# Kernel tuning notes

Hardware: AMD Instinct MI355X
Metric: run time of the kernel (lower is better)

Reference implementation:

```python
"""Two consecutive layers of a hybrid autoregressive decoder trunk with post-LN DeepNorm residuals.

Each layer:
  mixer sub-layer: one combined input projection of x (B, S, D) feeds two parallel causal token mixers
    A) stick-breaking attention: 8 heads x 128, no softmax, no positional encoding, strictly causal,
       swept in 128-query blocks
    B) chunked spatial gating unit (gMLP): 8 channel groups x 128, chunks of 128 positions,
       u * (W_s LN(v) + b) with a lower-triangular (diagonal included) 128x128 W_s per group
  each branch is projected to D_MODEL, merged with per-channel sigmoid gates computed from x,
  then a single output projection;  x <- LN(alpha * x + mixer(x))
  channel sub-layer: dense SwiGLU (even layers) or top-2-of-8 SwiGLU experts (odd layers);
  x <- LN(alpha * x + ffn(x))
Input x: (BATCH, SEQ, D_MODEL) float32.  Output: (BATCH, SEQ, D_MODEL).
"""
import jax
import jax.numpy as jnp
from jax import lax

D_MODEL = 2048
BATCH = 1
SEQ = 8192
DEPTH = 2

SB_HEADS = 8
SB_HEAD_DIM = 128
SB_WIDTH = SB_HEADS * SB_HEAD_DIM
SG_GROUPS = 8
SG_GROUP_DIM = 128
SG_WIDTH = SG_GROUPS * SG_GROUP_DIM
CHUNK = 128
Q_BLOCK = 128
N_BRANCH = 2
OFF_Q = 0
OFF_K = OFF_Q + SB_WIDTH
OFF_V = OFF_K + SB_WIDTH
OFF_U = OFF_V + SB_WIDTH
OFF_VG = OFF_U + SG_WIDTH
OFF_GATE = OFF_VG + SG_WIDTH
D_FF_DENSE = 5504
N_EXPERTS = 8
TOP_K = 2
D_FF_EXPERT = 7168
N_DENSE_LAYERS = (DEPTH + 1) // 2
N_MOE_LAYERS = DEPTH // 2
DEEPNORM_ALPHA = (2.0 * DEPTH) ** 0.25
DEEPNORM_BETA = (8.0 * DEPTH) ** -0.25
LN_EPS = 1e-5


def layer_norm(x, gain, bias):
    xf = x.astype(jnp.float32)
    mu = jnp.mean(xf, axis=-1, keepdims=True)
    var = jnp.mean(jnp.square(xf - mu), axis=-1, keepdims=True)
    y = (xf - mu) * lax.rsqrt(var + LN_EPS) * gain.astype(jnp.float32) + bias.astype(jnp.float32)
    return y.astype(x.dtype)


def stick_breaking_attention(q, k, v):
    B, S, H, Dh = q.shape
    n_blocks = S // Q_BLOCK
    scale = Dh ** -0.5
    key_pos = jnp.arange(S)

    def block(i):
        start = i * Q_BLOCK
        qb = lax.dynamic_slice_in_dim(q, start, Q_BLOCK, axis=1)
        z = jnp.einsum('bqhd,bkhd->bhqk', qb, k,
                       preferred_element_type=jnp.float32) * scale
        q_pos = start + jnp.arange(Q_BLOCK)
        before = key_pos[None, :] < q_pos[:, None]
        log_beta = jax.nn.log_sigmoid(z)
        log_keep = jnp.where(before, jax.nn.log_sigmoid(-z), 0.0)
        tail = lax.cumsum(log_keep, axis=3, reverse=True) - log_keep
        a = jnp.where(before, jnp.exp(log_beta + tail), 0.0)
        return jnp.einsum('bhqk,bkhd->bqhd', a.astype(v.dtype), v)

    out = lax.map(block, jnp.arange(n_blocks))
    return jnp.moveaxis(out, 0, 1).reshape(B, S, H * Dh)


def chunked_spatial_gating(u, v, sg_w, sg_b, ln_g, ln_b):
    B, S, G, Dg = v.shape
    v = layer_norm(v, ln_g.reshape(G, Dg), ln_b.reshape(G, Dg))
    vc = v.reshape(B, S // CHUNK, CHUNK, G, Dg)
    causal = jnp.tril(jnp.ones((CHUNK, CHUNK), dtype=bool))
    w = jnp.where(causal, sg_w, 0.0).astype(v.dtype)
    mixed = jnp.einsum('gts,bcsgd->bctgd', w, vc) + sg_b.T[None, None, :, :, None].astype(v.dtype)
    return (u * mixed.reshape(B, S, G, Dg)).reshape(B, S, G * Dg)


def hybrid_mixer(x, w_in, b_gate, sg_w, sg_b, sg_ln_g, sg_ln_b, w_branch_a, w_branch_b, w_out):
    B, S, D = x.shape
    proj = jnp.einsum('bsd,de->bse', x, w_in)
    q = proj[..., OFF_Q:OFF_K].reshape(B, S, SB_HEADS, SB_HEAD_DIM)
    k = proj[..., OFF_K:OFF_V].reshape(B, S, SB_HEADS, SB_HEAD_DIM)
    v = proj[..., OFF_V:OFF_U].reshape(B, S, SB_HEADS, SB_HEAD_DIM)
    u = jax.nn.gelu(proj[..., OFF_U:OFF_VG]).reshape(B, S, SG_GROUPS, SG_GROUP_DIM)
    vg = jax.nn.gelu(proj[..., OFF_VG:OFF_GATE]).reshape(B, S, SG_GROUPS, SG_GROUP_DIM)
    gates = jax.nn.sigmoid(proj[..., OFF_GATE:].reshape(B, S, N_BRANCH, D)
                           + b_gate.reshape(N_BRANCH, D))
    y_a = stick_breaking_attention(q, k, v) @ w_branch_a
    y_b = chunked_spatial_gating(u, vg, sg_w, sg_b, sg_ln_g, sg_ln_b) @ w_branch_b
    merged = gates[:, :, 0, :] * y_a + gates[:, :, 1, :] * y_b
    return merged @ w_out


def swiglu(x, w1, w3, w2):
    return (jax.nn.silu(x @ w1) * (x @ w3)) @ w2


def moe_swiglu(x, w_router, w1, w3, w2):
    logits = jnp.einsum('bsd,de->bse', x, w_router, preferred_element_type=jnp.float32)
    top_logits, top_idx = lax.top_k(logits, TOP_K)
    top_w = jax.nn.softmax(top_logits, axis=-1)
    combine = jnp.sum(jax.nn.one_hot(top_idx, N_EXPERTS, dtype=jnp.float32)
                      * top_w[..., None], axis=-2)
    y = jnp.zeros_like(x)
    for e in range(N_EXPERTS):
        y = y + combine[..., e:e + 1].astype(x.dtype) * swiglu(x, w1[e], w3[e], w2[e])
    return y


def setup_inputs(seed: int = 0) -> dict:
    key = jax.random.key(seed)
    ks = jax.random.split(key, 32)
    L, D = DEPTH, D_MODEL
    beta = DEEPNORM_BETA

    def nrm(k, shape, scale):
        return jax.random.normal(k, shape, jnp.float32) * scale

    x = nrm(ks[0], (BATCH, SEQ, D), 1.0)
    w_qk = nrm(ks[1], (L, D, 2 * SB_WIDTH), D ** -0.5)
    w_v = nrm(ks[2], (L, D, SB_WIDTH), beta * D ** -0.5)
    w_u = nrm(ks[3], (L, D, SG_WIDTH), beta * D ** -0.5)
    w_vg = nrm(ks[4], (L, D, SG_WIDTH), D ** -0.5)
    w_gt = nrm(ks[5], (L, D, N_BRANCH * D), D ** -0.5)
    w_in = jnp.concatenate([w_qk, w_v, w_u, w_vg, w_gt], axis=-1)
    b_gate = nrm(ks[6], (L, N_BRANCH * D), 0.02)
    sg_w = nrm(ks[7], (L, SG_GROUPS, CHUNK, CHUNK), CHUNK ** -0.5)
    sg_b = 1.0 + nrm(ks[8], (L, SG_GROUPS, CHUNK), 0.02)
    sg_ln_g = 1.0 + nrm(ks[9], (L, SG_WIDTH), 0.02)
    sg_ln_b = nrm(ks[10], (L, SG_WIDTH), 0.02)
    w_branch_a = nrm(ks[11], (L, SB_WIDTH, D), beta * SB_WIDTH ** -0.5)
    w_branch_b = nrm(ks[12], (L, SG_WIDTH, D), beta * SG_WIDTH ** -0.5)
    w_out = nrm(ks[13], (L, D, D), beta * D ** -0.5)
    ln1_g = 1.0 + nrm(ks[14], (L, D), 0.02)
    ln1_b = nrm(ks[15], (L, D), 0.02)
    ffn_w1 = nrm(ks[16], (N_DENSE_LAYERS, D, D_FF_DENSE), beta * D ** -0.5)
    ffn_w3 = nrm(ks[17], (N_DENSE_LAYERS, D, D_FF_DENSE), beta * D ** -0.5)
    ffn_w2 = nrm(ks[18], (N_DENSE_LAYERS, D_FF_DENSE, D), beta * D_FF_DENSE ** -0.5)
    moe_router = nrm(ks[19], (N_MOE_LAYERS, D, N_EXPERTS), D ** -0.5)
    moe_w1 = nrm(ks[20], (N_MOE_LAYERS, N_EXPERTS, D, D_FF_EXPERT), beta * D ** -0.5)
    moe_w3 = nrm(ks[21], (N_MOE_LAYERS, N_EXPERTS, D, D_FF_EXPERT), beta * D ** -0.5)
    moe_w2 = nrm(ks[22], (N_MOE_LAYERS, N_EXPERTS, D_FF_EXPERT, D), beta * D_FF_EXPERT ** -0.5)
    ln2_g = 1.0 + nrm(ks[23], (L, D), 0.02)
    ln2_b = nrm(ks[24], (L, D), 0.02)
    return {'x': x, 'w_in': w_in, 'b_gate': b_gate, 'sg_w': sg_w, 'sg_b': sg_b,
            'sg_ln_g': sg_ln_g, 'sg_ln_b': sg_ln_b, 'w_branch_a': w_branch_a,
            'w_branch_b': w_branch_b, 'w_out': w_out, 'ln1_g': ln1_g, 'ln1_b': ln1_b,
            'ffn_w1': ffn_w1, 'ffn_w3': ffn_w3, 'ffn_w2': ffn_w2, 'moe_router': moe_router,
            'moe_w1': moe_w1, 'moe_w3': moe_w3, 'moe_w2': moe_w2, 'ln2_g': ln2_g, 'ln2_b': ln2_b}


def reference(x, w_in, b_gate, sg_w, sg_b, sg_ln_g, sg_ln_b, w_branch_a, w_branch_b, w_out,
              ln1_g, ln1_b, ffn_w1, ffn_w3, ffn_w2, moe_router, moe_w1, moe_w3, moe_w2,
              ln2_g, ln2_b):
    for layer in range(DEPTH):
        mix = hybrid_mixer(x, w_in[layer], b_gate[layer], sg_w[layer], sg_b[layer],
                           sg_ln_g[layer], sg_ln_b[layer], w_branch_a[layer],
                           w_branch_b[layer], w_out[layer])
        x = layer_norm(DEEPNORM_ALPHA * x + mix, ln1_g[layer], ln1_b[layer])
        i = layer // 2
        if layer % 2 == 0:
            f = swiglu(x, ffn_w1[i], ffn_w3[i], ffn_w2[i])
        else:
            f = moe_swiglu(x, moe_router[i], moe_w1[i], moe_w3[i], moe_w2[i])
        x = layer_norm(DEEPNORM_ALPHA * x + f, ln2_g[layer], ln2_b[layer])
    return x
```

## Files before the change

kernel.hip:

```cpp
#define NEW_MASK 0x3FFFF
#include <hip/hip_runtime.h>
#include <cstdio>
#include <cstdint>

typedef unsigned short bf16;
constexpr int S = 8192, D = 2048, DIN = 9216, SBW = 1024, NH = 8, HD = 128, NG = 8;
constexpr int OFF_Q = 0, OFF_K = 1024, OFF_V = 2048, OFF_U = 3072, OFF_VG = 4096, OFF_GATE = 5120;
constexpr int FF_D = 5504, FF_E = 7168, NE = 8;
constexpr int MAXSLOT = 2 * S + NE * 256;
constexpr float ALPHA = 1.4142135623730951f;
constexpr float LN_EPS = 1e-5f;
constexpr float QSCALE = 0.08838834764831845f * 1.4426950408889634f;

__host__ __device__ __forceinline__ unsigned f2bf_u(float f) { unsigned u = __builtin_bit_cast(unsigned, f); return (u + 0x7fffu + ((u >> 16) & 1u)) >> 16; }
__host__ __device__ __forceinline__ bf16 f2bf(float f) { return (bf16)f2bf_u(f); }
__host__ __device__ __forceinline__ float bf2f(bf16 b) { return __builtin_bit_cast(float, ((unsigned)b) << 16); }
__host__ __device__ __forceinline__ unsigned pk2(float lo, float hi) { return f2bf_u(lo) | (f2bf_u(hi) << 16); }

constexpr size_t MiB = 1u << 20;
constexpr size_t WS_CTL = 0, CTL_ZERO_BYTES = 1 * MiB;
constexpr size_t WS_TINFO = 1 * MiB;
constexpr size_t WS_TW = WS_TINFO + (size_t)S * 16;
constexpr size_t WS_WIN = 2 * MiB;
constexpr size_t WS_WA = WS_WIN + 72 * MiB;
constexpr size_t WS_WB = WS_WA + 8 * MiB;
constexpr size_t WS_WOUT = WS_WB + 8 * MiB;
constexpr size_t WS_W13D = WS_WOUT + 16 * MiB;
constexpr size_t WS_W2D = WS_W13D + 43 * MiB;
constexpr size_t WS_W13E = WS_W2D + 22 * MiB;
constexpr size_t WS_W2E = WS_W13E + 448 * MiB;
constexpr size_t WS_XB = WS_W2E + 224 * MiB;
constexpr size_t WS_XC = WS_XB + 32 * MiB;
constexpr size_t WS_X1 = WS_XC + 64 * MiB;
constexpr size_t WS_X1B = WS_X1 + 64 * MiB;
constexpr size_t WS_Y = WS_X1B + 32 * MiB;
constexpr size_t WS_XG = WS_Y;
constexpr size_t WS_YS = WS_Y + 72 * MiB;
constexpr size_t WS_A = WS_YS + 144 * MiB;
constexpr size_t WS_P = WS_A;
constexpr size_t WS_AO = WS_P + 144 * MiB;
constexpr size_t WS_SO = WS_AO + 16 * MiB;
constexpr size_t WS_T = WS_SO + 16 * MiB;
constexpr size_t WS_MG = WS_T + 64 * MiB;
constexpr size_t WS_H = WS_A;
constexpr size_t WS_END = WS_A + 272 * MiB;
static_assert(WS_MG + 32 * MiB == WS_END && WS_END <= 1792 * MiB, "d_ws map");
constexpr int CW_TMO = 0, CW_CODE = 1;
constexpr int CW_CNT = 64;
constexpr int CW_BAR = 4096;
namespace mk {
#define LAS __attribute__((address_space(3)))
#define GAS __attribute__((address_space(1)))
typedef short bf16x8 __attribute__((ext_vector_type(8)));
typedef short s16x4 __attribute__((ext_vector_type(4)));
typedef float f32x2 __attribute__((ext_vector_type(2)));
typedef float f32x4 __attribute__((ext_vector_type(4)));
typedef float f32x16 __attribute__((ext_vector_type(16)));
typedef unsigned u32x2 __attribute__((ext_vector_type(2)));
typedef unsigned u32x4 __attribute__((ext_vector_type(4)));
typedef GAS unsigned gu32;

constexpr int NWAVES = 8, NTHREADS = 512;
struct Params { const float* in[21]; float* out; unsigned char* ws; int ph_lo, ph_hi, li, sub; };
static_assert(sizeof(Params) == 21 * 8 + 8 + 8 + 16, "Params has no holes");
constexpr int RING_BYTES = 131072;
constexpr int LDSCTL_OFF = RING_BYTES, MISC_OFF = LDSCTL_OFF + 320;
constexpr int LDS_BYTES = 147456;
#define RLX_AGENT __ATOMIC_RELAXED, __HIP_MEMORY_SCOPE_AGENT
#define LDS_WAIT() asm volatile("s_waitcnt lgkmcnt(0)" ::: "memory")
#define VM_WAIT() asm volatile("s_waitcnt vmcnt(0)" ::: "memory")
#define SBAR() __builtin_amdgcn_sched_barrier(0)

__device__ __forceinline__ unsigned cvt_pk_bf16(float lo, float hi) { unsigned r; asm volatile("v_cvt_pk_bf16_f32 %0, %1, %2" : "=v"(r) : "v"(lo), "v"(hi)); return r; }
__device__ __forceinline__ float fast_exp2(float x) { return __builtin_amdgcn_exp2f(x); }
__device__ __forceinline__ float fast_log2(float x) { return __builtin_amdgcn_logf(x); }
__device__ __forceinline__ float fast_rcp(float x) { return __builtin_amdgcn_rcpf(x); }
__device__ __forceinline__ float sigmoid_f(float x) { return fast_rcp(1.f + fast_exp2(-1.4426950408889634f * x)); }
__device__ __forceinline__ float gelu_tanh_f(float x) { const float y2 = 2.f * 0.7978845608028654f * 1.4426950408889634f * (x + 0.044715f * x * x * x); return x * fast_rcp(1.f + fast_exp2(-y2)); }

#define XB_TMO      128
#define XB_XCNT(j)  (256  + 64 * (j))
#define XB_XSUB(j)  (1280 + 64 * (j))
#define XB_XGEN(j)  (2304 + 64 * (j))
#define XB_TOP      3328
#define XB_TOPGEN   3392
#define XCD_BAR_WORDS 3456
#define XB_SPIN_CAP (1u << 22)
__device__ __forceinline__ unsigned xb_ld(unsigned* p)              { return __hip_atomic_load(p, __ATOMIC_RELAXED, __HIP_MEMORY_SCOPE_AGENT); }
__device__ __forceinline__ unsigned xb_add(unsigned* p, unsigned v) { return __hip_atomic_fetch_add(p, v, __ATOMIC_RELAXED, __HIP_MEMORY_SCOPE_AGENT); }
__device__ __forceinline__ unsigned xb_xcc_id() { return (unsigned)__builtin_amdgcn_s_getreg((3 << 11) | 20) & 0xFu; }
#define XB_SPIN(cond, bar) do { unsigned _sp = 0; while (cond) { __builtin_amdgcn_s_sleep(1); \
    if ((++_sp & 255u) == 0u) { if (xb_ld(&(bar)[XB_TMO])) break; if (_sp > XB_SPIN_CAP) { atomicAdd(&(bar)[XB_TMO], 1u); break; } } } } while (0)
struct XcdBarrier { unsigned* bar; unsigned x; volatile LAS unsigned* st; };
__device__ __forceinline__ XcdBarrier xcd_barrier_post(unsigned* bar, volatile LAS unsigned* st) {
    XcdBarrier b; b.bar = bar; b.x = xb_xcc_id(); b.st = st;
    if (threadIdx.x == 0) (void)xb_add(&bar[XB_XCNT(b.x)], 1u);
    return b;
}
__device__ __forceinline__ void xcd_barrier_complete(unsigned* bar, unsigned x, unsigned& nloc, unsigned& nx) {
    const unsigned G = gridDim.x * gridDim.y * gridDim.z;
    unsigned sum, cnt, mine, sp = 0u;
    for (;;) {
        sum = 0u; cnt = 0u; mine = 0u;
#pragma unroll
        for (unsigned j = 0; j < 16; ++j) { const unsigned c = xb_ld(&bar[XB_XCNT(j)]); sum += c; cnt += (c > 0u) ? 1u : 0u; mine = (j == x) ? c : mine; }
        if (sum == G) break;
        __builtin_amdgcn_s_sleep(1);
        if ((++sp & 255u) == 0u) { if (xb_ld(&bar[XB_TMO])) break; if (sp > XB_SPIN_CAP) { atomicAdd(&bar[XB_TMO], 1u); break; } }
    }
    nloc = mine > 0u ? mine : 1u; nx = cnt > 0u ? cnt : 1u;
}
__device__ __forceinline__ void xcd_barrier(const XcdBarrier& b) {
    asm volatile("s_waitcnt vmcnt(0)" ::: "memory");
    __syncthreads();
    if (threadIdx.x == 0) {
        unsigned* bar = b.bar;
        __builtin_amdgcn_s_waitcnt(0);
        unsigned nloc = b.st[0], nx = b.st[1];
        if (nloc == 0u) { xcd_barrier_complete(bar, b.x, nloc, nx); b.st[0] = nloc; b.st[1] = nx; }
        const unsigned old = xb_add(&bar[XB_XSUB(b.x)], 1u);
        const unsigned gen = old / nloc;
        if (old + 1u == (gen + 1u) * nloc) {
            __builtin_amdgcn_fence(__ATOMIC_RELEASE, "agent");
            asm volatile("s_waitcnt vmcnt(0)" ::: "memory");
            const unsigned og = xb_add(&bar[XB_TOP], 1u);
            const unsigned tg = og / nx;
            if (og + 1u == (tg + 1u) * nx) xb_add(&bar[XB_TOPGEN], 1u);
            else XB_SPIN(xb_ld(&bar[XB_TOPGEN]) == tg, bar);
            __builtin_amdgcn_fence(__ATOMIC_ACQUIRE, "agent");
            xb_add(&bar[XB_XGEN(b.x)], 1u);
            asm volatile("s_waitcnt vmcnt(0)" ::: "memory");
        } else {
            XB_SPIN(xb_ld(&bar[XB_XGEN(b.x)]) == gen, bar);
            __builtin_amdgcn_fence(__ATOMIC_ACQUIRE, "agent");
            asm volatile("s_waitcnt vmcnt(0)" ::: "memory");
        }
    }
    __syncthreads();
}

namespace pg8 {
constexpr int BM = 256, BK = 64, HALF = 128, HTB = HALF * BK * 2, STAGE_BYTES = 8 * HTB, NXCD = 8, WGM = 8;
__host__ __device__ __forceinline__ int lds_byte(int r, int c) { const int st = (r >> 4) * 2 + (c >> 5), rr = r & 15, cc = c & 31, ob = rr * 64 + cc * 2; return st * 1024 + (ob ^ (((ob >> 9) & 1) << 5)); }
__host__ __device__ __forceinline__ void stage_rc(int b, int& R, int& C) { const int st = b / 1024, sb = b % 1024, swz = sb ^ (((sb >> 9) & 1) << 5); R = (st >> 1) * 16 + swz / 64; C = (st & 1) * 32 + (swz % 64) / 2; }
__host__ __device__ __forceinline__ int perm32(int rho) { const int n = rho >> 4, i = rho & 15; return 8 * (i >> 2) + 4 * n + (i & 3); }

struct Unit { int pm, pn, kind, aux; const char* a; const char* b0; const char* b1; };
struct TileOrder {
    int nM, nN, nwg, G, c;
    __device__ __forceinline__ void init(int nM_, int nN_, int G_, int c_) { nM = nM_; nN = nN_; nwg = nM * nN; G = G_; c = c_; }
    __device__ __forceinline__ bool map(int i, int& pm, int& pn) const {
        const long L = (long)i * G + c; if (L >= nwg) return false;
        int wgid = (int)L; { const int q = nwg / NXCD, r = nwg % NXCD, xcd = wgid % NXCD, off = wgid / NXCD; wgid = (xcd < r ? xcd * (q + 1) : r * (q + 1) + (xcd - r) * q) + off; }
        const int nig = WGM * nN, gid = wgid / nig, fm = gid * WGM, gsz = (nM - fm) < WGM ? (nM - fm) : WGM;
        pm = fm + ((wgid % nig) % gsz); pn = (wgid % nig) / gsz; return true;
    }
};

template <class Epi, class Sched>
__device__ __forceinline__ void gemm_phase(LAS unsigned char* lds, const int lda, const int ldb, const int K, const Sched& S, const Epi& E) {
    const int tid = threadIdx.x, wid = __builtin_amdgcn_readfirstlane(tid >> 6), lane = tid & 63, wr = wid >> 2, wc = wid & 3, fr = lane & 15, fq = lane >> 4;
    const int nt = K / BK;
    unsigned voffA[2], voffB[2];
#pragma unroll
    for (int i = 0; i < 2; ++i) { int R, C; stage_rc(tid * 16 + i * 8192, R, C); const int Rb = Epi::PERM ? ((R & ~31) + perm32(R & 31)) : R;
        voffA[i] = (unsigned)(R * lda + C) * 2u; voffB[i] = (unsigned)(Rb * ldb + C) * 2u; }
    const size_t kstep = (size_t)(BK * 2);
    const size_t hstepA = (size_t)HALF * lda * 2;
    const unsigned ldsw = (unsigned)wid * 1024u;
    const int aoff = lds_byte(wr * 64 + fr, fq * 8), boff = lds_byte(wc * 32 + fr, fq * 8);
#define PG8_SA(b, h) (((b) * 2 + (h)) * HTB)
#define PG8_SB(b, h) ((4 + (b) * 2 + (h)) * HTB)
#define PG8_STAGE(bufoff, gbase, voff) do { _Pragma("unroll") for (int _i = 0; _i < 2; ++_i) \
        __builtin_amdgcn_global_load_lds((const unsigned*)((const char*)(gbase) + (voff)[_i]), (LAS unsigned*)(lds + (bufoff) + ldsw + _i * 8192), 16, 0, 0); } while (0)
#define PG8_LDA(dst, b, h) do { _Pragma("unroll") for (int m = 0; m < 4; ++m) _Pragma("unroll") for (int k = 0; k < 2; ++k) dst[m][k] = *(const LAS bf16x8*)(lds + PG8_SA(b, h) + aoff + m * 2048 + k * 1024); } while (0)
#define PG8_LDB(dst, b, h) do { _Pragma("unroll") for (int n = 0; n < 2; ++n) _Pragma("unroll") for (int k = 0; k < 2; ++k) dst[n][k] = *(const LAS bf16x8*)(lds + PG8_SB(b, h) + boff + n * 2048 + k * 1024); } while (0)
#define PG8_MMA(ai, bj, At, Bt) do { __builtin_amdgcn_s_setprio(1); _Pragma("unroll") for (int m = 0; m < 4; ++m) _Pragma("unroll") for (int n = 0; n < 2; ++n) _Pragma("unroll") for (int k = 0; k < 2; ++k) \
        acc[ai][bj][m][n] = __builtin_amdgcn_mfma_f32_16x16x32_bf16(Bt[n][k], At[m][k], acc[ai][bj][m][n], 0, 0, 0); __builtin_amdgcn_s_setprio(0); } while (0)
#define PG8_WAIT_V(n) asm volatile("s_waitcnt vmcnt(" #n ")" ::: "memory")
#define PG8_WAIT_L(n) asm volatile("s_waitcnt lgkmcnt(" #n ")" ::: "memory")
#define PG8_BAR __builtin_amdgcn_s_barrier()
#define PG8_SCHED __builtin_amdgcn_sched_barrier(0)
    Unit cur, nxt; int ui = 0;
    if (!S.next(0, cur)) return;
    f32x4 acc[2][2][4][2];
#pragma unroll
    for (int a = 0; a < 2; ++a)
#pragma unroll
        for (int b = 0; b < 2; ++b)
#pragma unroll
            for (int m = 0; m < 4; ++m)
#pragma unroll
                for (int n = 0; n < 2; ++n) acc[a][b][m][n] = (f32x4){0.f, 0.f, 0.f, 0.f};
    bf16x8 At[4][2], B0[2][2], B1[2][2];
    PG8_STAGE(PG8_SB(0, 0), cur.b0, voffB); PG8_STAGE(PG8_SB(0, 1), cur.b1, voffB); PG8_STAGE(PG8_SA(0, 0), cur.a, voffA); PG8_STAGE(PG8_SA(0, 1), cur.a + hstepA, voffA);
    if (wr == 1) PG8_BAR;
    PG8_WAIT_V(2); PG8_BAR;
    PG8_STAGE(PG8_SB(1, 0), cur.b0 + kstep, voffB); PG8_STAGE(PG8_SA(1, 0), cur.a + kstep, voffA); PG8_STAGE(PG8_SB(1, 1), cur.b1 + kstep, voffB);
    PG8_WAIT_V(6); PG8_BAR;
    for (;;) {
        const bool has_next = S.next(ui + 1, nxt);
        const char* nA = has_next ? nxt.a : cur.a; const char* nB0 = has_next ? nxt.b0 : cur.b0; const char* nB1 = has_next ? nxt.b1 : cur.b1;
        for (int t = 0; t < nt; t += 2) {
            const bool last = (t == nt - 2);
            const char* a1 = cur.a + (size_t)(t + 1) * kstep;
            const char* a2 = last ? nA : cur.a + (size_t)(t + 2) * kstep;
            const char* b2_0 = last ? nB0 : cur.b0 + (size_t)(t + 2) * kstep; const char* b2_1 = last ? nB1 : cur.b1 + (size_t)(t + 2) * kstep;
            const char* a3 = a2 + kstep; const char* b3_0 = b2_0 + kstep; const char* b3_1 = b2_1 + kstep;
            PG8_LDB(B0, 0, 0); PG8_LDB(B1, 0, 1); PG8_SCHED; PG8_LDA(At, 0, 0); PG8_STAGE(PG8_SA(1, 1), a1 + hstepA, voffA);
            PG8_WAIT_V(8); PG8_WAIT_L(0); PG8_BAR; PG8_MMA(0, 0, At, B0); PG8_MMA(0, 1, At, B1); PG8_BAR; PG8_SCHED;
            PG8_LDA(At, 0, 1); PG8_STAGE(PG8_SB(0, 0), b2_0, voffB); PG8_STAGE(PG8_SB(0, 1), b2_1, voffB); PG8_STAGE(PG8_SA(0, 0), a2, voffA);
            PG8_WAIT_V(8); PG8_WAIT_L(0); PG8_BAR; PG8_MMA(1, 0, At, B0); PG8_MMA(1, 1, At, B1); PG8_BAR; PG8_SCHED;
            PG8_LDB(B0, 1, 0); PG8_LDB(B1, 1, 1); PG8_SCHED; PG8_LDA(At, 1, 0); PG8_STAGE(PG8_SA(0, 1), a2 + hstepA, voffA);
            PG8_WAIT_V(8); PG8_WAIT_L(0); PG8_BAR; PG8_MMA(0, 0, At, B0); PG8_MMA(0, 1, At, B1); PG8_BAR; PG8_SCHED;
            PG8_LDA(At, 1, 1); PG8_STAGE(PG8_SB(1, 0), b3_0, voffB); PG8_STAGE(PG8_SB(1, 1), b3_1, voffB); PG8_STAGE(PG8_SA(1, 0), a3, voffA);
            PG8_WAIT_V(8); PG8_WAIT_L(0); PG8_BAR; PG8_MMA(1, 0, At, B0); PG8_MMA(1, 1, At, B1); PG8_BAR; PG8_SCHED;
        }
        if (wr == 0) PG8_BAR;
        E(acc, cur, wr, wc, fr, fq);
        if (!has_next) break;
#pragma unroll
        for (int a = 0; a < 2; ++a)
#pragma unroll
            for (int b = 0; b < 2; ++b)
#pragma unroll
                for (int m = 0; m < 4; ++m)
#pragma unroll
                    for (int n = 0; n < 2; ++n) acc[a][b][m][n] = (f32x4){0.f, 0.f, 0.f, 0.f};
        cur = nxt; ++ui;
        if (wr == 1) PG8_BAR;
    }
    PG8_WAIT_V(0);
    PG8_BAR;
#undef PG8_SA
#undef PG8_SB
#undef PG8_STAGE
#undef PG8_LDA
#undef PG8_LDB
#undef PG8_MMA
#undef PG8_WAIT_V
#undef PG8_WAIT_L
#undef PG8_BAR
#undef PG8_SCHED
}
}

namespace pg8 {
struct SchedPlain {
    TileOrder T; const char* A; const char* Bt; size_t tstepA, tstepB, hstepB;
    __device__ __forceinline__ void init(const bf16* A_, int lda, const bf16* Bt_, int ldb, int M, int N, int G, int c) {
        T.init(M / BM, N / BM, G, c); A = (const char*)A_; Bt = (const char*)Bt_; tstepA = (size_t)BM * lda * 2; tstepB = (size_t)BM * ldb * 2; hstepB = (size_t)HALF * ldb * 2; }
    __device__ __forceinline__ bool next(int i, Unit& u) const {
        int pm, pn; if (!T.map(i, pm, pn)) return false;
        u.pm = pm; u.pn = pn; u.kind = 0; u.aux = 0; u.a = A + (size_t)pm * tstepA; u.b0 = Bt + (size_t)pn * tstepB; u.b1 = u.b0 + hstepB; return true; }
};
struct SchedTwoSeg {
    TileOrder T; const char* A0; const char* A1; const char* B0t; const char* B1t; size_t tstepA, tstepB, hstepB;
    __device__ __forceinline__ void init(const bf16* A0_, const bf16* A1_, int lda, const bf16* B0_, const bf16* B1_, int ldb, int M, int N, int G, int c) {
        T.init(M / BM, N / BM, G, c); A0 = (const char*)A0_; A1 = (const char*)A1_; B0t = (const char*)B0_; B1t = (const char*)B1_; tstepA = (size_t)BM * lda * 2; tstepB = (size_t)BM * ldb * 2; hstepB = (size_t)HALF * ldb * 2; }
    __device__ __forceinline__ bool next(int i, Unit& u) const {
        int pm, pn; if (!T.map(i >> 1, pm, pn)) return false;
        const int seg = i & 1; u.pm = pm; u.pn = pn; u.kind = seg; u.aux = 0;
        u.a = (seg ? A1 : A0) + (size_t)pm * tstepA; u.b0 = (seg ? B1t : B0t) + (size_t)pn * tstepB; u.b1 = u.b0 + hstepB; return true; }
};
struct SchedMoe {
    TileOrder T; const char* A; const char* Bt; size_t tstepA, tstepB, hstepB, estepB; const volatile LAS int* pp;
    __device__ __forceinline__ void init(const bf16* A_, int lda, const bf16* Bt_, int ldb, int N, const volatile LAS int* pp_, int G, int c) {
        pp = pp_; const int np = pp[NE]; T.init(np, N / BM, G, c); A = (const char*)A_; Bt = (const char*)Bt_;
        tstepA = (size_t)BM * lda * 2; tstepB = (size_t)BM * ldb * 2; hstepB = (size_t)HALF * ldb * 2; estepB = (size_t)N * ldb * 2; }
    __device__ __forceinline__ bool next(int i, Unit& u) const {
        int pm, pn; if (!T.map(i, pm, pn)) return false;
        int e = 0;
#pragma unroll
        for (int j = 1; j < NE; ++j) e += (pm >= pp[j]) ? 1 : 0;
        u.pm = pm; u.pn = pn; u.kind = 0; u.aux = e; u.a = A + (size_t)pm * tstepA; u.b0 = Bt + (size_t)e * estepB + (size_t)pn * tstepB; u.b1 = u.b0 + hstepB; return true; }
};

typedef const f32x4 (&AccRef)[2][2][4][2];
struct EpiProj {
    static constexpr bool PERM = true;
    bf16* P; const float* bgate;
    __device__ __forceinline__ void operator()(AccRef acc, const Unit& u, int wr, int wc, int fr, int fq) const {
        const int row0 = u.pm * BM + wr * 64 + fr, col0 = u.pn * BM + wc * 32 + 8 * fq;
        const int mode = u.pn < 4 ? 0 : (u.pn < 12 ? 1 : (u.pn < 20 ? 2 : 3));
        f32x4 bv[2][2];
#pragma unroll
        for (int bj = 0; bj < 2; ++bj)
#pragma unroll
            for (int n = 0; n < 2; ++n) bv[bj][n] = (mode == 3) ? *(const f32x4*)(bgate + (col0 - OFF_GATE) + bj * HALF + 4 * n) : (f32x4){0.f, 0.f, 0.f, 0.f};
#pragma unroll
        for (int ai = 0; ai < 2; ++ai)
#pragma unroll
            for (int m = 0; m < 4; ++m) { bf16* rowp = P + (size_t)(row0 + ai * HALF + m * 16) * DIN + col0;
#pragma unroll
                for (int bj = 0; bj < 2; ++bj) { f32x4 v0 = acc[ai][bj][m][0], v1 = acc[ai][bj][m][1];
                    if (mode == 0) { v0 = v0 * QSCALE; v1 = v1 * QSCALE; }
                    else if (mode == 2) {
#pragma unroll
                        for (int j = 0; j < 4; ++j) { v0[j] = gelu_tanh_f(v0[j]); v1[j] = gelu_tanh_f(v1[j]); } }
                    else if (mode == 3) { v0 = v0 + bv[bj][0]; v1 = v1 + bv[bj][1];
#pragma unroll
                        for (int j = 0; j < 4; ++j) { v0[j] = sigmoid_f(v0[j]); v1[j] = sigmoid_f(v1[j]); } }
                    u32x4 w; w.x = cvt_pk_bf16(v0[0], v0[1]); w.y = cvt_pk_bf16(v0[2], v0[3]); w.z = cvt_pk_bf16(v1[0], v1[1]); w.w = cvt_pk_bf16(v1[2], v1[3]);
                    *(u32x4*)(rowp + bj * HALF) = w; } }
    }
};
__device__ __forceinline__ f32x4 bf4_to_f32(u32x2 w) { f32x4 r; r[0] = __builtin_bit_cast(float, w.x << 16); r[1] = __builtin_bit_cast(float, w.x & 0xffff0000u); r[2] = __builtin_bit_cast(float, w.y << 16); r[3] = __builtin_bit_cast(float, w.y & 0xffff0000u); return r; }
struct EpiBranch {
    static constexpr bool PERM = false;
    float* T; bf16* MG; const bf16* P;
    __device__ __forceinline__ void operator()(AccRef acc, const Unit& u, int wr, int wc, int fr, int fq) const {
        const int row0 = u.pm * BM + wr * 64 + fr, col0 = u.pn * BM + wc * 32 + 4 * fq;
        const int goff = OFF_GATE + (u.kind ? D : 0);
#pragma unroll
        for (int ai = 0; ai < 2; ++ai)
#pragma unroll
            for (int m = 0; m < 4; ++m) { const size_t row = (size_t)(row0 + ai * HALF + m * 16);
#pragma unroll
                for (int bj = 0; bj < 2; ++bj)
#pragma unroll
                    for (int n = 0; n < 2; ++n) { const int col = col0 + bj * HALF + n * 16;
                        const f32x4 g = bf4_to_f32(*(const u32x2*)(P + row * DIN + goff + col));
                        if (u.kind == 0) { *(f32x4*)(T + row * D + col) = g * acc[ai][bj][m][n]; }
                        else { const f32x4 t = *(const f32x4*)(T + row * D + col); const f32x4 o = t + g * acc[ai][bj][m][n];
                            u32x2 w; w.x = cvt_pk_bf16(o[0], o[1]); w.y = cvt_pk_bf16(o[2], o[3]); *(u32x2*)(MG + row * D + col) = w; } } }
    }
};
struct EpiResid {
    static constexpr bool PERM = false;
    float* Y; const float* X;
    __device__ __forceinline__ void operator()(AccRef acc, const Unit& u, int wr, int wc, int fr, int fq) const {
        const int row0 = u.pm * BM + wr * 64 + fr, col0 = u.pn * BM + wc * 32 + 4 * fq;
#pragma unroll
        for (int ai = 0; ai < 2; ++ai)
#pragma unroll
            for (int m = 0; m < 4; ++m) { const size_t off = (size_t)(row0 + ai * HALF + m * 16) * D + col0;
#pragma unroll
                for (int bj = 0; bj < 2; ++bj)
#pragma unroll
                    for (int n = 0; n < 2; ++n) { f32x4 o = acc[ai][bj][m][n];
                        if (X) { const f32x4 x = *(const f32x4*)(X + off + bj * HALF + n * 16); o = o + x * ALPHA; }
                        *(f32x4*)(Y + off + bj * HALF + n * 16) = o; } }
    }
};
struct EpiSwiGlu {
    static constexpr bool PERM = true;
    bf16* H; long ldh;
    __device__ __forceinline__ void operator()(AccRef acc, const Unit& u, int wr, int wc, int fr, int fq) const {
        const int row0 = u.pm * BM + wr * 64 + fr, col0 = u.pn * HALF + wc * 32 + 8 * fq;
#pragma unroll
        for (int ai = 0; ai < 2; ++ai)
#pragma unroll
            for (int m = 0; m < 4; ++m) { bf16* rowp = H + (size_t)(row0 + ai * HALF + m * 16) * ldh + col0;
                f32x4 o[2];
#pragma unroll
                for (int n = 0; n < 2; ++n) { const f32x4 a = acc[ai][0][m][n], b = acc[ai][1][m][n];
#pragma unroll
                    for (int j = 0; j < 4; ++j) o[n][j] = a[j] * sigmoid_f(a[j]) * b[j]; }
                u32x4 w; w.x = cvt_pk_bf16(o[0][0], o[0][1]); w.y = cvt_pk_bf16(o[0][2], o[0][3]); w.z = cvt_pk_bf16(o[1][0], o[1][1]); w.w = cvt_pk_bf16(o[1][2], o[1][3]);
                *(u32x4*)rowp = w; }
    }
};
}

struct Frame {
    LAS unsigned char* lds;
    volatile LAS unsigned* MISC;
    gu32* ctl;
    int tid, lane, wave, vcu, G;
};
__device__ __forceinline__ float wave_sum(float v) {
#pragma unroll
    for (int o = 1; o < 64; o <<= 1) v += __shfl_xor(v, o);
    return v;
}
__device__ __forceinline__ void cvt_tile(const float* __restrict__ W, int ldw, bf16* __restrict__ WT, int ldt, int k0, int n0, int rs, int ro, LAS unsigned char* scr, int lane) {
    const int kq = lane & 3, nq = lane >> 2;
    const float* src = W + (size_t)(k0 + kq) * ldw + n0 + 4 * nq;
    f32x4 v[16];
#pragma unroll
    for (int j = 0; j < 16; ++j) v[j] = *(const f32x4*)(src + (size_t)(4 * j) * ldw);
#pragma unroll
    for (int j = 0; j < 16; ++j) {
        const int k = 4 * j + kq;
        const unsigned w01 = cvt_pk_bf16(v[j][0], v[j][1]), w23 = cvt_pk_bf16(v[j][2], v[j][3]);
        const int cb = (((k >> 3) ^ (nq & 7)) << 4) | ((k & 7) << 1);
        LAS unsigned char* p = scr + (4 * nq) * 128 + cb;
        *(LAS unsigned short*)(p) = (unsigned short)(w01 & 0xffffu);
        *(LAS unsigned short*)(p + 128) = (unsigned short)(w01 >> 16);
        *(LAS unsigned short*)(p + 256) = (unsigned short)(w23 & 0xffffu);
        *(LAS unsigned short*)(p + 384) = (unsigned short)(w23 >> 16);
    }
    LDS_WAIT(); asm volatile("" ::: "memory");
    const int c = lane & 7;
#pragma unroll
    for (int r = 0; r < 8; ++r) {
        const int n = (lane >> 3) + 8 * r;
        const u32x4 o = *(const LAS u32x4*)(scr + n * 128 + ((c ^ ((n >> 2) & 7)) << 4));
        const int ng = n0 + n, drow = (ng >> 7) * rs + (ng & 127) + ro;
        *(u32x4*)(WT + (size_t)drow * ldt + k0 + 8 * c) = o;
    }
    LDS_WAIT(); asm volatile("" ::: "memory");
}
struct CvtSeg { const float* W; bf16* WT; int K, N, rs, ro; };
__device__ __forceinline__ void p0_convert(Frame& F, const Params& p) {
    unsigned char* ws = p.ws;
    LAS unsigned char* scr = F.lds + F.wave * 8192;
    const int gw = F.vcu * NWAVES + F.wave, NGW = F.G * NWAVES;
    constexpr int NSEG = 2 + 2 + 2 + 2 + 3 + 3;
    for (int sgi = 0; sgi < NSEG; ++sgi) {
        const float* W; bf16* WT; int K, N, rs = 128, ro = 0, reps = 1; size_t wstep = 0, tstep = 0;
        if (sgi < 2)       { W = p.in[1] + (size_t)sgi * D * DIN; WT = (bf16*)(ws + WS_WIN) + (size_t)sgi * DIN * D; K = D; N = DIN; }
        else if (sgi < 4)  { W = p.in[7] + (size_t)(sgi - 2) * SBW * D; WT = (bf16*)(ws + WS_WA) + (size_t)(sgi - 2) * D * SBW; K = SBW; N = D; }
        else if (sgi < 6)  { W = p.in[8] + (size_t)(sgi - 4) * SBW * D; WT = (bf16*)(ws + WS_WB) + (size_t)(sgi - 4) * D * SBW; K = SBW; N = D; }
        else if (sgi < 8)  { W = p.in[9] + (size_t)(sgi - 6) * D * D; WT = (bf16*)(ws + WS_WOUT) + (size_t)(sgi - 6) * D * D; K = D; N = D; }
        else if (sgi == 8) { W = p.in[12]; WT = (bf16*)(ws + WS_W13D); K = D; N = FF_D; rs = 256; ro = 0; }
        else if (sgi == 9) { W = p.in[13]; WT = (bf16*)(ws + WS_W13D); K = D; N = FF_D; rs = 256; ro = 128; }
        else if (sgi == 10){ W = p.in[14]; WT = (bf16*)(ws + WS_W2D); K = FF_D; N = D; }
        else if (sgi == 11){ W = p.in[16]; WT = (bf16*)(ws + WS_W13E); K = D; N = FF_E; rs = 256; ro = 0; reps = NE; wstep = (size_t)D * FF_E; tstep = (size_t)2 * FF_E * D; }
        else if (sgi == 12){ W = p.in[17]; WT = (bf16*)(ws + WS_W13E); K = D; N = FF_E; rs = 256; ro = 128; reps = NE; wstep = (size_t)D * FF_E; tstep = (size_t)2 * FF_E * D; }
        else               { W = p.in[18]; WT = (bf16*)(ws + WS_W2E); K = FF_E; N = D; reps = NE; wstep = (size_t)FF_E * D; tstep = (size_t)D * FF_E; }
        const int ntn = N / 64, ntk = K / 64, per = ntn * ntk, tot = per * reps;
        for (int it = gw; it < tot; it += NGW) {
            const int rep = it / per, r = it - rep * per, kt = r / ntn, nti = r - kt * ntn;
            cvt_tile(W + (size_t)rep * wstep, N, WT + (size_t)rep * tstep, K, kt * 64, nti * 64, rs, ro, scr, F.lane);
        }
    }
    { const f32x4* x = (const f32x4*)p.in[0]; u32x2* o = (u32x2*)(ws + WS_XB); const size_t n4 = (size_t)S * D / 4;
        for (size_t i = (size_t)blockIdx.x * NTHREADS + F.tid; i < n4; i += (size_t)F.G * NTHREADS) { const f32x4 v = x[i]; u32x2 w; w.x = cvt_pk_bf16(v[0], v[1]); w.y = cvt_pk_bf16(v[2], v[3]); o[i] = w; } }
}

namespace att {
#define KSWZ(row, colB) ((row) * 256 + ((colB) ^ (((row) & 7) << 4)))
__device__ __forceinline__ int crow(int r, int hi) { return (r & 3) + 8 * (r >> 2) + 4 * hi; }
__device__ __forceinline__ int v_st(int k, int c) { const int kk = (k & ~0xC) | ((k & 4) << 1) | ((k & 8) >> 1); return ((kk >> 3) * 4 + (c >> 5)) * 512 + ((kk & 7) * 32 + (c & 31)) * 2; }
__device__ __forceinline__ int v_rd_base(int lane) { return ((lane & 3) << 3) | (((lane >> 2) & 3) << 6) | (((lane >> 4) & 1) << 5) | (((lane >> 5) & 1) << 8); }
constexpr int v_rd_off(int d0, int ks, int half) { return d0 * 512 + ks * 4096 + half * 2048; }
template <int OFF> __device__ __forceinline__ s16x4 tr_read(int vb) {
    s16x4 r; asm volatile("ds_read_b64_tr_b16 %0, %1 offset:%2" : "=&v"(r) : "v"(vb), "i"(OFF) : "memory"); return r;
}
template <int D0> __device__ __forceinline__ void pv_one(f32x16& od, int vb, bf16x8 pa0, bf16x8 pa1, bf16x8 pa2, bf16x8 pa3) {
    const s16x4 l0 = tr_read<v_rd_off(D0, 0, 0)>(vb), h0 = tr_read<v_rd_off(D0, 0, 1)>(vb), l1 = tr_read<v_rd_off(D0, 1, 0)>(vb), h1 = tr_read<v_rd_off(D0, 1, 1)>(vb);
    const s16x4 l2 = tr_read<v_rd_off(D0, 2, 0)>(vb), h2 = tr_read<v_rd_off(D0, 2, 1)>(vb), l3 = tr_read<v_rd_off(D0, 3, 0)>(vb), h3 = tr_read<v_rd_off(D0, 3, 1)>(vb);
    asm volatile("s_waitcnt lgkmcnt(0)" ::: "memory"); SBAR();
#define PK(L, H) (bf16x8){L[0], L[1], L[2], L[3], H[0], H[1], H[2], H[3]}
    od = __builtin_amdgcn_mfma_f32_32x32x16_bf16(pa0, PK(l0, h0), od, 0, 0, 0);
    od = __builtin_amdgcn_mfma_f32_32x32x16_bf16(pa1, PK(l1, h1), od, 0, 0, 0);
    od = __builtin_amdgcn_mfma_f32_32x32x16_bf16(pa2, PK(l2, h2), od, 0, 0, 0);
    od = __builtin_amdgcn_mfma_f32_32x32x16_bf16(pa3, PK(l3, h3), od, 0, 0, 0);
#undef PK
}
__device__ __forceinline__ void qkt(f32x16& p0, f32x16& p1, const LAS unsigned char* Ks, const bf16x8* qr, int r32, int hi) {
    p0 = f32x16{}; p1 = f32x16{};
#pragma unroll
    for (int d0 = 0; d0 < 8; ++d0) { const int cb = (d0 * 16 + hi * 8) * 2;
        const bf16x8 b0 = *(const LAS bf16x8*)(Ks + KSWZ(r32, cb));
        const bf16x8 b1 = *(const LAS bf16x8*)(Ks + KSWZ(32 + r32, cb));
        p0 = __builtin_amdgcn_mfma_f32_32x32x16_bf16(b0, qr[d0], p0, 0, 0, 0);
        p1 = __builtin_amdgcn_mfma_f32_32x32x16_bf16(b1, qr[d0], p1, 0, 0, 0); }
}
__device__ __forceinline__ void stick_tile(f32x16& p0, f32x16& p1, float& Rm, int hi, bf16x8& pa0, bf16x8& pa1, bf16x8& pa2, bf16x8& pa3) {
    float I[8][4];
#pragma unroll
    for (int g = 0; g < 8; ++g) {
#pragma unroll
        for (int e = 3; e >= 0; --e) {
            const float z = (g < 4) ? p0[4 * g + e] : p1[4 * (g - 4) + e];
            const float sp = fast_log2(1.f + fast_exp2(fminf(z, 126.f)));
            I[g][e] = (e == 3) ? sp : I[g][e + 1] + sp;
        }
    }
    float IS[9];
    IS[8] = hi ? 0.f : Rm;
#pragma unroll
    for (int g = 7; g >= 0; --g) IS[g] = IS[g + 1] + I[g][0];
    float TB[8];
#pragma unroll
    for (int g = 0; g < 8; ++g) {
        const auto rr = __builtin_amdgcn_permlane32_swap(__float_as_uint(IS[g]), __float_as_uint(IS[g + 1]), false, false);
        const float sel = hi ? __uint_as_float(rr[0]) : __uint_as_float(rr[1]);
        TB[g] = IS[g + 1] + sel;
    }
    { const auto rr = __builtin_amdgcn_permlane32_swap(__float_as_uint(IS[0]), __float_as_uint(IS[0]), false, false);
      const float other = hi ? __uint_as_float(rr[0]) : __uint_as_float(rr[1]);
      Rm = IS[0] + other; }
#pragma unroll
    for (int g = 0; g < 8; ++g)
#pragma unroll
        for (int e = 0; e < 4; ++e) {
            const float z = (g < 4) ? p0[4 * g + e] : p1[4 * (g - 4) + e];
            const float a = fast_exp2(z - (TB[g] + I[g][e]));
            if (g < 4) p0[4 * g + e] = a; else p1[4 * (g - 4) + e] = a;
        }
#define PK4(P, BASE, OUT) do { unsigned a0 = cvt_pk_bf16(P[BASE + 0], P[BASE + 1]), a1 = cvt_pk_bf16(P[BASE + 2], P[BASE + 3]);   \
    unsigned b0 = cvt_pk_bf16(P[BASE + 4], P[BASE + 5]), b1 = cvt_pk_bf16(P[BASE + 6], P[BASE + 7]);                              \
    auto r0 = __builtin_amdgcn_permlane32_swap(a0, b0, false, false); auto r1 = __builtin_amdgcn_permlane32_swap(a1, b1, false, false); \
    u32x4 w = {r0[0], r1[0], r0[1], r1[1]}; OUT = __builtin_bit_cast(bf16x8, w); } while (0)
    PK4(p0, 0, pa0); PK4(p0, 8, pa1); PK4(p1, 0, pa2); PK4(p1, 8, pa3);
#undef PK4
}
constexpr int SHM_V = 16384, SHM_K = 16384;
__device__ __forceinline__ void attn_unit(const bf16* __restrict__ P, bf16* __restrict__ AO, int h, int qb, LAS unsigned char* lds, int tid, int wid, int lane) {
    const int r32 = lane & 31, hi = lane >> 5;
    LAS unsigned char* V_lds = lds; LAS unsigned char* K_lds = lds + 2 * SHM_V;
    const int t0 = qb * 256 + wid * 32;
    bf16x8 qr[8];
    { const bf16* Qw = P + (size_t)(t0 + r32) * DIN + OFF_Q + h * HD + hi * 8;
#pragma unroll
      for (int d0 = 0; d0 < 8; ++d0) qr[d0] = *(const bf16x8*)(Qw + d0 * 16); }
    const int sr = tid >> 4, sc = (tid & 15) * 8, vst0 = v_st(sr, sc), vst1 = v_st(32 + sr, sc);
    const int vb0 = (int)(unsigned)(uintptr_t)V_lds + v_rd_base(lane);
    const bf16* Kg = P + OFF_K + h * HD + sc; const bf16* Vg = P + OFF_V + h * HD + sc;
    bf16x8 vs0, vs1, ks0, ks1;
#define SLOAD(k0) do { vs0 = *(const bf16x8*)(Vg + (size_t)((k0) + sr) * DIN); vs1 = *(const bf16x8*)(Vg + (size_t)((k0) + 32 + sr) * DIN); \
    ks0 = *(const bf16x8*)(Kg + (size_t)((k0) + sr) * DIN); ks1 = *(const bf16x8*)(Kg + (size_t)((k0) + 32 + sr) * DIN); } while (0)
#define SWRITE(b) do { *(LAS bf16x8*)(V_lds + (b) * SHM_V + vst0) = vs0; *(LAS bf16x8*)(V_lds + (b) * SHM_V + vst1) = vs1; const int kc = sc * 2; \
    *(LAS bf16x8*)(K_lds + (b) * SHM_K + KSWZ(sr, kc)) = ks0; *(LAS bf16x8*)(K_lds + (b) * SHM_K + KSWZ(32 + sr, kc)) = ks1; } while (0)
    f32x16 o[4] = {};
    float Rm = 0.f; bool wdone = false;
    volatile LAS unsigned* flg = (volatile LAS unsigned*)(lds + 2 * SHM_V + 2 * SHM_K);
    const int jtop = 4 * qb + 3, jw = 4 * qb + (wid >> 1);
    SLOAD(jtop * 64); VM_WAIT(); SWRITE(0); __syncthreads();
    for (int j = jtop; j >= 0; --j) {
        const int buf = (jtop - j) & 1;
        if (j > 0) SLOAD((j - 1) * 64);
        if (j <= jw) {
            f32x16 p0, p1;
            qkt(p0, p1, K_lds + buf * SHM_K, qr, r32, hi);
            if (j == jw) {
                const int t = t0 + r32, kb = j * 64;
#pragma unroll
                for (int r = 0; r < 16; ++r) { if (kb + crow(r, hi) >= t) p0[r] = -1e30f; if (kb + 32 + crow(r, hi) >= t) p1[r] = -1e30f; }
            }
            bf16x8 pa0, pa1, pa2, pa3;
            stick_tile(p0, p1, Rm, hi, pa0, pa1, pa2, pa3);
            wdone = __all(Rm > 152.f);
            const int vb = vb0 + buf * SHM_V;
            pv_one<0>(o[0], vb, pa0, pa1, pa2, pa3); pv_one<1>(o[1], vb, pa0, pa1, pa2, pa3); pv_one<2>(o[2], vb, pa0, pa1, pa2, pa3); pv_one<3>(o[3], vb, pa0, pa1, pa2, pa3);
        }
        if (j > 0) { VM_WAIT(); SWRITE(buf ^ 1); }
        if (lane == 0) flg[(j & 1) * 8 + wid] = (j <= jw && wdone) ? 1u : 0u;
        __syncthreads();
        { unsigned all = 1u;
#pragma unroll
          for (int w = 0; w < NWAVES; ++w) all &= flg[(j & 1) * 8 + w];
          if (all) break; }
    }
    bf16* Ow = AO + (size_t)t0 * SBW + h * HD;
#pragma unroll
    for (int r = 0; r < 16; ++r) { const int orow = crow(r, hi);
#pragma unroll
        for (int d0 = 0; d0 < 4; ++d0) Ow[(size_t)orow * SBW + d0 * 32 + r32] = f2bf(o[d0][r]); }
#undef SLOAD
#undef SWRITE
}
__device__ __forceinline__ void sgu_unit(const bf16* __restrict__ P, bf16* __restrict__ SO, const float* __restrict__ sgw, const float* __restrict__ sgb, const float* __restrict__ lng, const float* __restrict__ lnb,
                                         int c, int g, LAS unsigned char* lds, int tid, int wid, int lane) {
    const int r32 = lane & 31, hi = lane >> 5;
    {
        const int s = tid >> 2, qd = tid & 3;
        const bf16* src = P + (size_t)(c * 128 + s) * DIN + OFF_VG + g * 128 + qd * 32;
        float x[32];
#pragma unroll
        for (int i = 0; i < 4; ++i) { const u32x4 w = *(const u32x4*)(src + 8 * i);
#pragma unroll
            for (int j = 0; j < 4; ++j) { x[8 * i + 2 * j] = __builtin_bit_cast(float, w[j] << 16); x[8 * i + 2 * j + 1] = __builtin_bit_cast(float, w[j] & 0xffff0000u); } }
        float sm = 0.f;
#pragma unroll
        for (int i = 0; i < 32; ++i) sm += x[i];
        sm += __shfl_xor(sm, 1); sm += __shfl_xor(sm, 2);
        const float mu = sm * (1.f / 128.f);
        float q = 0.f;
#pragma unroll
        for (int i = 0; i < 32; ++i) { x[i] -= mu; q += x[i] * x[i]; }
        q += __shfl_xor(q, 1); q += __shfl_xor(q, 2);
        const float rstd = rsqrtf(q * (1.f / 128.f) + LN_EPS);
        const float* gg = lng + g * 128 + qd * 32; const float* bb = lnb + g * 128 + qd * 32;
#pragma unroll
        for (int i = 0; i < 4; ++i) { u32x4 w;
#pragma unroll
            for (int j = 0; j < 4; ++j) { const int ch = 8 * i + 2 * j; w[j] = cvt_pk_bf16(x[ch] * rstd * gg[ch] + bb[ch], x[ch + 1] * rstd * gg[ch + 1] + bb[ch + 1]); }
            *(LAS u32x4*)(lds + (s >> 6) * SHM_V + v_st(s & 63, qd * 32 + 8 * i)) = w; }
    }
    __syncthreads();
    const int tb = wid >> 1, dh = wid & 1;
    f32x16 o[2] = {};
    const int vb0 = (int)(unsigned)(uintptr_t)lds + v_rd_base(lane);
    const int t = 32 * tb + r32;
    const float* wrow = sgw + ((size_t)g * 128 + t) * 128;
#pragma unroll
    for (int kt = 0; kt < 2; ++kt) {
        if (64 * kt <= 32 * tb + 31) {
            bf16x8 pa[4];
#pragma unroll
            for (int ks = 0; ks < 4; ++ks) { const int s0 = 64 * kt + 16 * ks + 8 * hi;
                const f32x4 w0 = *(const f32x4*)(wrow + s0), w1 = *(const f32x4*)(wrow + s0 + 4);
                u32x4 w; w.x = cvt_pk_bf16(s0 + 0 <= t ? w0[0] : 0.f, s0 + 1 <= t ? w0[1] : 0.f); w.y = cvt_pk_bf16(s0 + 2 <= t ? w0[2] : 0.f, s0 + 3 <= t ? w0[3] : 0.f);
                w.z = cvt_pk_bf16(s0 + 4 <= t ? w1[0] : 0.f, s0 + 5 <= t ? w1[1] : 0.f); w.w = cvt_pk_bf16(s0 + 6 <= t ? w1[2] : 0.f, s0 + 7 <= t ? w1[3] : 0.f);
                pa[ks] = __builtin_bit_cast(bf16x8, w); }
            const int vb = vb0 + kt * SHM_V;
            if (dh == 0) { pv_one<0>(o[0], vb, pa[0], pa[1], pa[2], pa[3]); pv_one<1>(o[1], vb, pa[0], pa[1], pa[2], pa[3]); }
            else         { pv_one<2>(o[0], vb, pa[0], pa[1], pa[2], pa[3]); pv_one<3>(o[1], vb, pa[0], pa[1], pa[2], pa[3]); }
        }
    }
#pragma unroll
    for (int r = 0; r < 16; ++r) { const int tt = 32 * tb + crow(r, hi); const float bt = sgb[g * 128 + tt]; const size_t row = (size_t)(c * 128 + tt);
#pragma unroll
        for (int i = 0; i < 2; ++i) { const int d = 64 * dh + 32 * i + r32;
            const float u = bf2f(P[row * DIN + OFF_U + g * 128 + d]);
            SO[row * SBW + g * 128 + d] = f2bf(u * (o[i][r] + bt)); } }
    __syncthreads();
}
}

template <int MODE, bool ROUTE>
__device__ __forceinline__ void ln_phase(Frame& F, const float* __restrict__ Y, const float* __restrict__ X1, const float* __restrict__ YS, const int* __restrict__ tinfo, const float* __restrict__ tw,
                                         const float* __restrict__ g, const float* __restrict__ b, float* __restrict__ XF, bf16* __restrict__ XBo, const float* __restrict__ Wr, int* cnt, int* tinfo_o, float* tw_o) {
    const int gw = F.vcu * NWAVES + F.wave, NGW = F.G * NWAVES, lane = F.lane;
    for (int row = gw; row < S; row += NGW) {
        f32x4 v[8];
        if (MODE == 1) {
            const int e0 = tinfo[row * 4 + 0], p0 = tinfo[row * 4 + 1], e1 = tinfo[row * 4 + 2], p1 = tinfo[row * 4 + 3];
            const int r0 = 256 * (int)F.MISC[16 + e0] + p0, r1 = 256 * (int)F.MISC[16 + e1] + p1;
            const float w0 = tw[row * 2], w1 = tw[row * 2 + 1];
            const f32x4* x = (const f32x4*)(X1 + (size_t)row * D); const f32x4* y0 = (const f32x4*)(YS + (size_t)r0 * D); const f32x4* y1 = (const f32x4*)(YS + (size_t)r1 * D);
#pragma unroll
            for (int j = 0; j < 8; ++j) v[j] = x[lane + 64 * j] * ALPHA + (y0[lane + 64 * j] * w0 + y1[lane + 64 * j] * w1);
        } else {
            const f32x4* y = (const f32x4*)(Y + (size_t)row * D);
#pragma unroll
            for (int j = 0; j < 8; ++j) v[j] = y[lane + 64 * j];
        }
        float s = 0.f;
#pragma unroll
        for (int j = 0; j < 8; ++j) s += (v[j][0] + v[j][1]) + (v[j][2] + v[j][3]);
        const float mu = wave_sum(s) * (1.f / D);
        float q = 0.f;
#pragma unroll
        for (int j = 0; j < 8; ++j) { v[j] = v[j] - mu; q += (v[j][0] * v[j][0] + v[j][1] * v[j][1]) + (v[j][2] * v[j][2] + v[j][3] * v[j][3]); }
        const float rstd = rsqrtf(wave_sum(q) * (1.f / D) + LN_EPS);
#pragma unroll
        for (int j = 0; j < 8; ++j) { const f32x4 gg = ((const f32x4*)g)[lane + 64 * j], bb = ((const f32x4*)b)[lane + 64 * j];
            v[j] = v[j] * rstd * gg + bb;
            if (XF) ((f32x4*)(XF + (size_t)row * D))[lane + 64 * j] = v[j];
            if (XBo) { u32x2 w; w.x = cvt_pk_bf16(v[j][0], v[j][1]); w.y = cvt_pk_bf16(v[j][2], v[j][3]); ((u32x2*)(XBo + (size_t)row * D))[lane + 64 * j] = w; } }
        if (ROUTE) {
            float acc[NE];
#pragma unroll
            for (int e = 0; e < NE; ++e) acc[e] = 0.f;
#pragma unroll
            for (int j = 0; j < 8; ++j)
#pragma unroll
                for (int i = 0; i < 4; ++i) { const int d = 4 * (lane + 64 * j) + i; const float xv = v[j][i];
                    const f32x4 w0 = *(const f32x4*)(Wr + (size_t)d * NE), w1 = *(const f32x4*)(Wr + (size_t)d * NE + 4);
                    acc[0] = fmaf(xv, w0[0], acc[0]); acc[1] = fmaf(xv, w0[1], acc[1]); acc[2] = fmaf(xv, w0[2], acc[2]); acc[3] = fmaf(xv, w0[3], acc[3]);
                    acc[4] = fmaf(xv, w1[0], acc[4]); acc[5] = fmaf(xv, w1[1], acc[5]); acc[6] = fmaf(xv, w1[2], acc[6]); acc[7] = fmaf(xv, w1[3], acc[7]); }
#pragma unroll
            for (int e = 0; e < NE; ++e) acc[e] = wave_sum(acc[e]);
            if (lane == 0) {
                int i0 = 0; float l0 = acc[0];
#pragma unroll
                for (int e = 1; e < NE; ++e) if (acc[e] > l0) { l0 = acc[e]; i0 = e; }
                int i1 = -1; float l1 = -3.4e38f;
#pragma unroll
                for (int e = 0; e < NE; ++e) if (e != i0 && acc[e] > l1) { l1 = acc[e]; i1 = e; }
                const float e1 = expf(l1 - l0), w0 = 1.f / (1.f + e1), w1 = e1 / (1.f + e1);
                const int p0 = atomicAdd(&cnt[i0], 1), p1 = atomicAdd(&cnt[i1], 1);
                tinfo_o[row * 4 + 0] = i0; tinfo_o[row * 4 + 1] = p0; tinfo_o[row * 4 + 2] = i1; tinfo_o[row * 4 + 3] = p1;
                tw_o[row * 2] = w0; tw_o[row * 2 + 1] = w1;
            }
        }
    }
}
__device__ __forceinline__ void moe_table(Frame& F, const int* cnt) {
    if (F.tid == 0) { int acc = 0;
        for (int e = 0; e < NE; ++e) { F.MISC[16 + e] = (unsigned)acc; acc += (__hip_atomic_load(cnt + e, RLX_AGENT) + 255) / 256; }
        F.MISC[16 + NE] = (unsigned)acc; }
    __syncthreads();
}
__device__ __forceinline__ void gather_phase(Frame& F, const bf16* __restrict__ X1B, const int* __restrict__ tinfo, bf16* __restrict__ XG) {
    const int gw = F.vcu * NWAVES + F.wave, NGW = F.G * NWAVES, lane = F.lane;
    for (int it = gw; it < 2 * S; it += NGW) {
        const int t = it >> 1, k = it & 1;
        const int e = tinfo[t * 4 + 2 * k], pos = tinfo[t * 4 + 2 * k + 1];
        const int row = 256 * (int)F.MISC[16 + e] + pos;
        const u32x4* src = (const u32x4*)(X1B + (size_t)t * D); u32x4* dst = (u32x4*)(XG + (size_t)row * D);
#pragma unroll
        for (int j = 0; j < 4; ++j) dst[lane + 64 * j] = src[lane + 64 * j];
    }
}

constexpr int N_PHASES = 18;
__global__ void __launch_bounds__(NTHREADS, 2) mega(Params p) {
    extern __shared__ __attribute__((aligned(16))) unsigned char lds_raw[];
    Frame F;
    F.lds = (LAS unsigned char*)lds_raw;
    F.MISC = (volatile LAS unsigned*)(F.lds + MISC_OFF);
    F.tid = threadIdx.x; F.lane = F.tid & 63; F.wave = __builtin_amdgcn_readfirstlane(F.tid >> 6);
    F.G = gridDim.x; { const int bx = blockIdx.x; F.vcu = (F.G % 8 == 0) ? (bx % 8) * (F.G / 8) + bx / 8 : bx; }
    unsigned char* ws = p.ws;
    F.ctl = (gu32*)(ws + WS_CTL);
    for (int u = F.tid; u < (LDS_BYTES - LDSCTL_OFF) / 4; u += NTHREADS) ((LAS unsigned*)(F.lds + LDSCTL_OFF))[u] = 0u;
    __syncthreads();
    const int lo = p.ph_lo, hi = p.ph_hi;
    XcdBarrier bar; bar.bar = (unsigned*)(ws + WS_CTL) + CW_BAR + p.li * XCD_BAR_WORDS; bar.x = 0; bar.st = nullptr;
    if (hi - lo > 1) bar = xcd_barrier_post((unsigned*)(ws + WS_CTL) + CW_BAR + p.li * XCD_BAR_WORDS, F.MISC + 8);
#ifndef PH_ENABLE
#define PH_ENABLE 0x3FFFFu
#endif
#define IN(k) ((((unsigned)PH_ENABLE >> ((k) % 32)) & 1u) && lo <= (k) && (k) < hi)
#define SEAM(k) do { if (IN(k) && IN((k) + 1)) xcd_barrier(bar); } while (0)

    int* cnt = (int*)(ws + WS_CTL) + CW_CNT; int* tinfo = (int*)(ws + WS_TINFO); float* tw = (float*)(ws + WS_TW);
    bf16* XB = (bf16*)(ws + WS_XB); float* XC = (float*)(ws + WS_XC); float* X1 = (float*)(ws + WS_X1); bf16* X1B = (bf16*)(ws + WS_X1B);
    float* Y = (float*)(ws + WS_Y); bf16* XG = (bf16*)(ws + WS_XG); float* YS = (float*)(ws + WS_YS);
    bf16* P = (bf16*)(ws + WS_P); bf16* AO = (bf16*)(ws + WS_AO); bf16* SO = (bf16*)(ws + WS_SO); float* T = (float*)(ws + WS_T); bf16* MG = (bf16*)(ws + WS_MG);
    bf16* H = (bf16*)(ws + WS_H);
    const int bx = (int)blockIdx.x;

    if (IN(0)) { p0_convert(F, p); } SEAM(0);

#define COMMON_PHASES(layer) do { \
        const int pb = 1 + 8 * layer; \
        const float* xres = layer == 0 ? p.in[0] : XC; \
        if (IN(pb + 0)) { \
            pg8::SchedPlain Sc; Sc.init(XB, D, (const bf16*)(ws + WS_WIN) + (size_t)layer * DIN * D, D, S, DIN, F.G, bx); \
            pg8::EpiProj E{P, p.in[2] + layer * 2 * D}; \
            pg8::gemm_phase<pg8::EpiProj, pg8::SchedPlain>(F.lds, D, D, D, Sc, E); \
        } SEAM(pb + 0); \
        if (IN(pb + 1)) { \
            if (p.sub & 1) for (int u = F.vcu; u < NH * (S / 256); u += F.G) att::attn_unit(P, AO, u / (S / 256), u % (S / 256), F.lds, F.tid, F.wave, F.lane); \
            if (p.sub & 2) for (int u = F.vcu; u < (S / 128) * NG; u += F.G) \
                att::sgu_unit(P, SO, p.in[3] + (size_t)layer * NG * 128 * 128, p.in[4] + layer * NG * 128, p.in[5] + layer * SBW, p.in[6] + layer * SBW, u >> 3, u & 7, F.lds, F.tid, F.wave, F.lane); \
        } SEAM(pb + 1); \
        if (IN(pb + 2)) { \
            pg8::SchedTwoSeg Sc; Sc.init(AO, SO, SBW, (const bf16*)(ws + WS_WA) + (size_t)layer * D * SBW, (const bf16*)(ws + WS_WB) + (size_t)layer * D * SBW, SBW, S, D, F.G, bx); \
            pg8::EpiBranch E{T, MG, P}; \
            pg8::gemm_phase<pg8::EpiBranch, pg8::SchedTwoSeg>(F.lds, SBW, SBW, SBW, Sc, E); \
        } SEAM(pb + 2); \
        if (IN(pb + 3)) { \
            pg8::SchedPlain Sc; Sc.init(MG, D, (const bf16*)(ws + WS_WOUT) + (size_t)layer * D * D, D, S, D, F.G, bx); \
            pg8::EpiResid E{Y, xres}; \
            pg8::gemm_phase<pg8::EpiResid, pg8::SchedPlain>(F.lds, D, D, D, Sc, E); \
        } SEAM(pb + 3); \
    } while (0)
    COMMON_PHASES(0);

            if (IN(5)) { ln_phase<0, false>(F, Y, nullptr, nullptr, nullptr, nullptr, p.in[10], p.in[11], X1, X1B, nullptr, nullptr, nullptr, nullptr); } SEAM(5);
            if (IN(6)) {
                pg8::SchedPlain Sc; Sc.init(X1B, D, (const bf16*)(ws + WS_W13D), D, S, 2 * FF_D, F.G, bx);
                pg8::EpiSwiGlu E{H, FF_D};
                pg8::gemm_phase<pg8::EpiSwiGlu, pg8::SchedPlain>(F.lds, D, D, D, Sc, E);
            } SEAM(6);
            if (IN(7)) {
                pg8::SchedPlain Sc; Sc.init(H, FF_D, (const bf16*)(ws + WS_W2D), FF_D, S, D, F.G, bx);
                pg8::EpiResid E{Y, X1};
                pg8::gemm_phase<pg8::EpiResid, pg8::SchedPlain>(F.lds, FF_D, FF_D, FF_D, Sc, E);
            } SEAM(7);
            if (IN(8)) { ln_phase<0, false>(F, Y, nullptr, nullptr, nullptr, nullptr, p.in[19], p.in[20], XC, XB, nullptr, nullptr, nullptr, nullptr); } SEAM(8);
    COMMON_PHASES(1);

            if (IN(13)) { ln_phase<0, true>(F, Y, nullptr, nullptr, nullptr, nullptr, p.in[10] + D, p.in[11] + D, X1, X1B, p.in[15], cnt, tinfo, tw); } SEAM(13);
            if (IN(14)) { moe_table(F, cnt); gather_phase(F, X1B, tinfo, XG); } SEAM(14);
            if (IN(15)) {
                moe_table(F, cnt);
                pg8::SchedMoe Sc; Sc.init(XG, D, (const bf16*)(ws + WS_W13E), D, 2 * FF_E, (const volatile LAS int*)(F.MISC + 16), F.G, bx);
                pg8::EpiSwiGlu E{H, FF_E};
                pg8::gemm_phase<pg8::EpiSwiGlu, pg8::SchedMoe>(F.lds, D, D, D, Sc, E);
            } SEAM(15);
            if (IN(16)) {
                moe_table(F, cnt);
                pg8::SchedMoe Sc; Sc.init(H, FF_E, (const bf16*)(ws + WS_W2E), FF_E, D, (const volatile LAS int*)(F.MISC + 16), F.G, bx);
                pg8::EpiResid E{YS, nullptr};
                pg8::gemm_phase<pg8::EpiResid, pg8::SchedMoe>(F.lds, FF_E, FF_E, FF_E, Sc, E);
            } SEAM(16);
            if (IN(17)) { moe_table(F, cnt); ln_phase<1, false>(F, nullptr, X1, YS, tinfo, tw, p.in[19] + D, p.in[20] + D, p.out, nullptr, nullptr, nullptr, nullptr, nullptr); }
#undef COMMON_PHASES
#undef IN
#undef SEAM
}
}

#ifndef NEW_MASK
#define NEW_MASK 0x3FFFFu
#endif
#ifndef NEW_ATT
#define NEW_ATT 1
#endif
#ifndef NEW_SGU
#define NEW_SGU 1
#endif
#ifndef FUSE
#define FUSE 1
#endif
extern "C" void kernel_launch(void* const* d_in, const int* in_sizes, int n_in, void* d_out, int out_size, void* d_ws, size_t ws_size, hipStream_t stream) {
    static int grid = 0;
    if (grid == 0) {
        if (n_in != 21 || ws_size < WS_END) { fprintf(stderr, "kernel_launch: unexpected n_in %d / ws %zu (need %zu)\n", n_in, ws_size, (size_t)WS_END); grid = -1; return; }
        int dev = 0, cus = 0, per_cu = 0;
        if (hipGetDevice(&dev) != hipSuccess || hipDeviceGetAttribute(&cus, hipDeviceAttributeMultiprocessorCount, dev) != hipSuccess) { grid = -1; return; }
        if (hipFuncSetAttribute((const void*)mk::mega, hipFuncAttributeMaxDynamicSharedMemorySize, mk::LDS_BYTES) != hipSuccess) { fprintf(stderr, "kernel_launch: hipFuncSetAttribute failed\n"); grid = -1; return; }
        if (hipOccupancyMaxActiveBlocksPerMultiprocessor(&per_cu, (const void*)mk::mega, mk::NTHREADS, mk::LDS_BYTES) != hipSuccess || per_cu < 1) { fprintf(stderr, "kernel_launch: occupancy query says %d\n", per_cu); }
        (void)hipGetLastError();
        grid = cus;
    }
    if (grid < 0) return;
    char* ws = (char*)d_ws;
    (void)hipMemsetAsync(ws + WS_CTL, 0, CTL_ZERO_BYTES, stream);
    mk::Params prm{};
    for (int i = 0; i < 21; ++i) prm.in[i] = (const float*)d_in[i];
    prm.out = (float*)d_out; prm.ws = (unsigned char*)d_ws; prm.sub = (NEW_ATT ? 1 : 0) | (NEW_SGU ? 2 : 0);
    const unsigned mask = NEW_MASK;
#if NEW_MASK != 0x3FFFFu || !NEW_ATT || !NEW_SGU
    const float* x_in = (const float*)d_in[0];
    const float* w_in = (const float*)d_in[1];   const float* b_gate = (const float*)d_in[2];
    const float* sg_w = (const float*)d_in[3];   const float* sg_b = (const float*)d_in[4];
    const float* sg_ln_g = (const float*)d_in[5]; const float* sg_ln_b = (const float*)d_in[6];
    const float* w_a = (const float*)d_in[7];    const float* w_b = (const float*)d_in[8];   const float* w_out = (const float*)d_in[9];
    const float* ln1_g = (const float*)d_in[10]; const float* ln1_b = (const float*)d_in[11];
    const float* ffn_w1 = (const float*)d_in[12]; const float* ffn_w3 = (const float*)d_in[13]; const float* ffn_w2 = (const float*)d_in[14];
    const float* moe_router = (const float*)d_in[15];
    const float* moe_w1 = (const float*)d_in[16]; const float* moe_w3 = (const float*)d_in[17]; const float* moe_w2 = (const float*)d_in[18];
    const float* ln2_g = (const float*)d_in[19]; const float* ln2_b = (const float*)d_in[20];
    float* out = (float*)d_out;
    int* cnt = (int*)(ws + WS_CTL) + CW_CNT; int* tinfo = (int*)(ws + WS_TINFO); float* tw = (float*)(ws + WS_TW);
    bf16* XB = (bf16*)(ws + WS_XB); float* XC = (float*)(ws + WS_XC); float* X1 = (float*)(ws + WS_X1); bf16* X1B = (bf16*)(ws + WS_X1B);
    float* Y = (float*)(ws + WS_Y); bf16* XG = (bf16*)(ws + WS_XG); float* YS = (float*)(ws + WS_YS);
    bf16* P = (bf16*)(ws + WS_P); bf16* AO = (bf16*)(ws + WS_AO); bf16* SO = (bf16*)(ws + WS_SO); float* T = (float*)(ws + WS_T); bf16* MG = (bf16*)(ws + WS_MG);
    bf16* H = (bf16*)(ws + WS_H); float* LNV = T;
    const dim3 blk(256);
#endif
    int li = 0;
    for (int ph = 0; ph < mk::N_PHASES;) {
        if (mask & (1u << ph)) {
            int hi = ph + 1;
            if (FUSE) while (hi < mk::N_PHASES && (mask & (1u << hi)) && !(((hi - 1) == 2 || (hi - 1) == 10) && !(NEW_ATT && NEW_SGU))) ++hi;
            prm.ph_lo = ph; prm.ph_hi = hi; prm.li = li++;
            hipLaunchKernelGGL(mk::mega, dim3(grid), dim3(mk::NTHREADS), mk::LDS_BYTES, stream, prm);
#if NEW_MASK != 0x3FFFFu || !NEW_ATT || !NEW_SGU
            if (ph <= 2 && 2 < hi) { if (!NEW_ATT) hipLaunchKernelGGL(nv::attn, dim3(S * NH / 4), blk, 0, stream, P, AO);
                if (!NEW_SGU) { hipLaunchKernelGGL(nv::sgu_ln, dim3(S * NG / 4), blk, 0, stream, P, sg_ln_g, sg_ln_b, LNV); hipLaunchKernelGGL(nv::sgu_mix, dim3(64 * NG), blk, 0, stream, P, LNV, sg_w, sg_b, SO); } }
            if (ph <= 10 && 10 < hi) { if (!NEW_ATT) hipLaunchKernelGGL(nv::attn, dim3(S * NH / 4), blk, 0, stream, P, AO);
                if (!NEW_SGU) { hipLaunchKernelGGL(nv::sgu_ln, dim3(S * NG / 4), blk, 0, stream, P, sg_ln_g + SBW, sg_ln_b + SBW, LNV); hipLaunchKernelGGL(nv::sgu_mix, dim3(64 * NG), blk, 0, stream, P, LNV, sg_w + (size_t)NG * 128 * 128, sg_b + NG * 128, SO); } }
#endif
            ph = hi; continue;
        }
#if NEW_MASK != 0x3FFFFu || !NEW_ATT || !NEW_SGU
        const int layer = ph >= 9 ? 1 : 0; const int k = ph == 0 ? -1 : (ph - 1) % 8 + (ph >= 14 ? 8 : 0);
        const float* xres = layer == 0 ? x_in : XC;
        if (ph == 0) hipLaunchKernelGGL(nv::cvt_bf16, dim3(2048), blk, 0, stream, x_in, XB, (size_t)S * D / 4);
        else if (ph == 1 || ph == 9) hipLaunchKernelGGL((nv::gemm<bf16, nv::EpiProj, false>), dim3(DIN / 64, S / 64), blk, 0, stream, XB, nullptr, w_in + (size_t)layer * D * DIN, nullptr, D, 0, DIN, S, DIN, D, nv::EpiProj{P, b_gate + layer * 2 * D});
        else if (ph == 2 || ph == 10) { hipLaunchKernelGGL(nv::attn, dim3(S * NH / 4), blk, 0, stream, P, AO);
            hipLaunchKernelGGL(nv::sgu_ln, dim3(S * NG / 4), blk, 0, stream, P, sg_ln_g + layer * SBW, sg_ln_b + layer * SBW, LNV);
            hipLaunchKernelGGL(nv::sgu_mix, dim3(64 * NG), blk, 0, stream, P, LNV, sg_w + (size_t)layer * NG * 128 * 128, sg_b + layer * NG * 128, SO); }
        else if (ph == 3 || ph == 11) { hipLaunchKernelGGL((nv::gemm<bf16, nv::EpiGateA, false>), dim3(D / 64, S / 64), blk, 0, stream, AO, nullptr, w_a + (size_t)layer * SBW * D, nullptr, SBW, 0, D, S, D, SBW, nv::EpiGateA{T, P});
            hipLaunchKernelGGL((nv::gemm<bf16, nv::EpiGateB, false>), dim3(D / 64, S / 64), blk, 0, stream, SO, nullptr, w_b + (size_t)layer * SBW * D, nullptr, SBW, 0, D, S, D, SBW, nv::EpiGateB{T, P, MG}); }
        else if (ph == 4 || ph == 12) hipLaunchKernelGGL((nv::gemm<bf16, nv::EpiResid, false>), dim3(D / 64, S / 64), blk, 0, stream, MG, nullptr, w_out + (size_t)layer * D * D, nullptr, D, 0, D, S, D, D, nv::EpiResid{Y, xres});
        else if (ph == 5) hipLaunchKernelGGL(nv::ln_rows, dim3(S / 4), blk, 0, stream, Y, nullptr, nullptr, nullptr, nullptr, nullptr, ln1_g, ln1_b, X1, X1B);
        else if (ph == 6) hipLaunchKernelGGL((nv::gemm<bf16, nv::EpiSwiGlu, true>), dim3(FF_D / 64, S / 64), blk, 0, stream, X1B, nullptr, ffn_w1, ffn_w3, D, 0, FF_D, S, FF_D, D, nv::EpiSwiGlu{H, FF_D});
        else if (ph == 7) hipLaunchKernelGGL((nv::gemm<bf16, nv::EpiResid, false>), dim3(D / 64, S / 64), blk, 0, stream, H, nullptr, ffn_w2, nullptr, FF_D, 0, D, S, D, FF_D, nv::EpiResid{Y, X1});
        else if (ph == 8) hipLaunchKernelGGL(nv::ln_rows, dim3(S / 4), blk, 0, stream, Y, nullptr, nullptr, nullptr, nullptr, nullptr, ln2_g, ln2_b, XC, XB);
        else if (ph == 13) { hipLaunchKernelGGL(nv::ln_rows, dim3(S / 4), blk, 0, stream, Y, nullptr, nullptr, nullptr, nullptr, nullptr, ln1_g + D, ln1_b + D, X1, X1B);
            hipLaunchKernelGGL(nv::moe_route, dim3(S / 4), blk, 0, stream, X1, moe_router, cnt, tinfo, tw); }
        else if (ph == 14) hipLaunchKernelGGL(nv::moe_gather, dim3(S * 2 / 4), blk, 0, stream, X1B, tinfo, cnt, XG);
        else if (ph == 15) { for (int e = 0; e < NE; ++e) hipLaunchKernelGGL((nv::gemm<bf16, nv::EpiSwiGlu, true>), dim3(FF_E / 64, S / 64), blk, 0, stream, XG, cnt, moe_w1 + (size_t)e * D * FF_E, moe_w3 + (size_t)e * D * FF_E, D, e, FF_E, S, FF_E, D, nv::EpiSwiGlu{H, FF_E}); }
        else if (ph == 16) { for (int e = 0; e < NE; ++e) hipLaunchKernelGGL((nv::gemm<bf16, nv::EpiStoreF, false>), dim3(D / 64, S / 64), blk, 0, stream, H, cnt, moe_w2 + (size_t)e * FF_E * D, nullptr, FF_E, e, D, S, D, FF_E, nv::EpiStoreF{YS, D}); }
        else if (ph == 17) hipLaunchKernelGGL(nv::ln_rows, dim3(S / 4), blk, 0, stream, nullptr, X1, YS, tinfo, tw, cnt, ln2_g + D, ln2_b + D, out, nullptr);
        (void)k;
#endif
        ++ph;
    }
}
```

Measured before the change: 3.683 ms.

## Scatter MoE tokens in router LN and split-K the tail of expert down-projection

The router layer-norm now writes each token's bf16 activations straight into per-expert regions of a new gather buffer, which removes the separate gather phase and its grid barrier. The MoE up-projection now addresses A through per-expert strides. The MoE down-projection schedules full-K tiles for as many panels as fill whole waves, then splits the remaining panels four ways along K into a separate partial-sum buffer that the final layer-norm adds back. This targets the wave-quantisation tail in the down GEMM, at the cost of extra fp32 partial traffic and a larger workspace.

```diff
diff --git a/kernel.hip b/kernel.hip
--- a/kernel.hip
+++ b/kernel.hip
@@ -34,7 +34,7 @@
 constexpr size_t WS_X1 = WS_XC + 64 * MiB;
 constexpr size_t WS_X1B = WS_X1 + 64 * MiB;
 constexpr size_t WS_Y = WS_X1B + 32 * MiB;
-constexpr size_t WS_XG = WS_Y;
+constexpr size_t WS_YS2 = WS_Y;
 constexpr size_t WS_YS = WS_Y + 72 * MiB;
 constexpr size_t WS_A = WS_YS + 144 * MiB;
 constexpr size_t WS_P = WS_A;
@@ -44,7 +44,9 @@
 constexpr size_t WS_MG = WS_T + 64 * MiB;
 constexpr size_t WS_H = WS_A;
 constexpr size_t WS_END = WS_A + 272 * MiB;
-static_assert(WS_MG + 32 * MiB == WS_END && WS_END <= 1792 * MiB, "d_ws map");
+constexpr size_t WS_XG = WS_END;
+constexpr size_t WS_END2 = WS_XG + 256 * MiB;
+static_assert(WS_MG + 32 * MiB == WS_END && WS_END2 <= 1792 * MiB, "d_ws map");
 constexpr int CW_TMO = 0, CW_CODE = 1;
 constexpr int CW_CNT = 64;
 constexpr int CW_BAR = 4096;
@@ -145,7 +147,7 @@
 __host__ __device__ __forceinline__ void stage_rc(int b, int& R, int& C) { const int st = b / 1024, sb = b % 1024, swz = sb ^ (((sb >> 9) & 1) << 5); R = (st >> 1) * 16 + swz / 64; C = (st & 1) * 32 + (swz % 64) / 2; }
 __host__ __device__ __forceinline__ int perm32(int rho) { const int n = rho >> 4, i = rho & 15; return 8 * (i >> 2) + 4 * n + (i & 3); }
 
-struct Unit { int pm, pn, kind, aux; const char* a; const char* b0; const char* b1; };
+struct Unit { int pm, pn, kind, aux, nt, pad; const char* a; const char* b0; const char* b1; };
 struct TileOrder {
     int nM, nN, nwg, G, c;
     __device__ __forceinline__ void init(int nM_, int nN_, int G_, int c_) { nM = nM_; nN = nN_; nwg = nM * nN; G = G_; c = c_; }
@@ -158,9 +160,8 @@
 };
 
 template <class Epi, class Sched>
-__device__ __forceinline__ void gemm_phase(LAS unsigned char* lds, const int lda, const int ldb, const int K, const Sched& S, const Epi& E) {
+__device__ __forceinline__ void gemm_phase(LAS unsigned char* lds, const int lda, const int ldb, const Sched& S, const Epi& E) {
     const int tid = threadIdx.x, wid = __builtin_amdgcn_readfirstlane(tid >> 6), lane = tid & 63, wr = wid >> 2, wc = wid & 3, fr = lane & 15, fq = lane >> 4;
-    const int nt = K / BK;
     unsigned voffA[2], voffB[2];
 #pragma unroll
     for (int i = 0; i < 2; ++i) { int R, C; stage_rc(tid * 16 + i * 8192, R, C); const int Rb = Epi::PERM ? ((R & ~31) + perm32(R & 31)) : R;
@@ -201,6 +202,7 @@
     for (;;) {
         const bool has_next = S.next(ui + 1, nxt);
         const char* nA = has_next ? nxt.a : cur.a; const char* nB0 = has_next ? nxt.b0 : cur.b0; const char* nB1 = has_next ? nxt.b1 : cur.b1;
+        const int nt = cur.nt;
         for (int t = 0; t < nt; t += 2) {
             const bool last = (t == nt - 2);
             const char* a1 = cur.a + (size_t)(t + 1) * kstep;
@@ -247,33 +249,53 @@
 
 namespace pg8 {
 struct SchedPlain {
-    TileOrder T; const char* A; const char* Bt; size_t tstepA, tstepB, hstepB;
-    __device__ __forceinline__ void init(const bf16* A_, int lda, const bf16* Bt_, int ldb, int M, int N, int G, int c) {
-        T.init(M / BM, N / BM, G, c); A = (const char*)A_; Bt = (const char*)Bt_; tstepA = (size_t)BM * lda * 2; tstepB = (size_t)BM * ldb * 2; hstepB = (size_t)HALF * ldb * 2; }
+    TileOrder T; const char* A; const char* Bt; size_t tstepA, tstepB, hstepB; int nt;
+    __device__ __forceinline__ void init(const bf16* A_, int lda, const bf16* Bt_, int ldb, int M, int N, int K, int G, int c) {
+        nt = K / BK; T.init(M / BM, N / BM, G, c); A = (const char*)A_; Bt = (const char*)Bt_; tstepA = (size_t)BM * lda * 2; tstepB = (size_t)BM * ldb * 2; hstepB = (size_t)HALF * ldb * 2; }
     __device__ __forceinline__ bool next(int i, Unit& u) const {
         int pm, pn; if (!T.map(i, pm, pn)) return false;
-        u.pm = pm; u.pn = pn; u.kind = 0; u.aux = 0; u.a = A + (size_t)pm * tstepA; u.b0 = Bt + (size_t)pn * tstepB; u.b1 = u.b0 + hstepB; return true; }
+        u.pm = pm; u.pn = pn; u.kind = 0; u.aux = 0; u.nt = nt; u.pad = 0; u.a = A + (size_t)pm * tstepA; u.b0 = Bt + (size_t)pn * tstepB; u.b1 = u.b0 + hstepB; return true; }
 };
 struct SchedTwoSeg {
-    TileOrder T; const char* A0; const char* A1; const char* B0t; const char* B1t; size_t tstepA, tstepB, hstepB;
-    __device__ __forceinline__ void init(const bf16* A0_, const bf16* A1_, int lda, const bf16* B0_, const bf16* B1_, int ldb, int M, int N, int G, int c) {
-        T.init(M / BM, N / BM, G, c); A0 = (const char*)A0_; A1 = (const char*)A1_; B0t = (const char*)B0_; B1t = (const char*)B1_; tstepA = (size_t)BM * lda * 2; tstepB = (size_t)BM * ldb * 2; hstepB = (size_t)HALF * ldb * 2; }
+    TileOrder T; const char* A0; const char* A1; const char* B0t; const char* B1t; size_t tstepA, tstepB, hstepB; int nt;
+    __device__ __forceinline__ void init(const bf16* A0_, const bf16* A1_, int lda, const bf16* B0_, const bf16* B1_, int ldb, int M, int N, int K, int G, int c) {
+        nt = K / BK; T.init(M / BM, N / BM, G, c); A0 = (const char*)A0_; A1 = (const char*)A1_; B0t = (const char*)B0_; B1t = (const char*)B1_; tstepA = (size_t)BM * lda * 2; tstepB = (size_t)BM * ldb * 2; hstepB = (size_t)HALF * ldb * 2; }
     __device__ __forceinline__ bool next(int i, Unit& u) const {
         int pm, pn; if (!T.map(i >> 1, pm, pn)) return false;
-        const int seg = i & 1; u.pm = pm; u.pn = pn; u.kind = seg; u.aux = 0;
+        const int seg = i & 1; u.pm = pm; u.pn = pn; u.kind = seg; u.aux = 0; u.nt = nt; u.pad = 0;
         u.a = (seg ? A1 : A0) + (size_t)pm * tstepA; u.b0 = (seg ? B1t : B0t) + (size_t)pn * tstepB; u.b1 = u.b0 + hstepB; return true; }
 };
-struct SchedMoe {
-    TileOrder T; const char* A; const char* Bt; size_t tstepA, tstepB, hstepB, estepB; const volatile LAS int* pp;
-    __device__ __forceinline__ void init(const bf16* A_, int lda, const bf16* Bt_, int ldb, int N, const volatile LAS int* pp_, int G, int c) {
-        pp = pp_; const int np = pp[NE]; T.init(np, N / BM, G, c); A = (const char*)A_; Bt = (const char*)Bt_;
-        tstepA = (size_t)BM * lda * 2; tstepB = (size_t)BM * ldb * 2; hstepB = (size_t)HALF * ldb * 2; estepB = (size_t)N * ldb * 2; }
+struct SchedMoeUp {
+    TileOrder T; const char* A; const char* Bt; size_t tstepA, tstepB, hstepB, estepA, estepB; const volatile LAS int* pp; int nt;
+    __device__ __forceinline__ void init(const bf16* A_, int lda, const bf16* Bt_, int ldb, int N, int K, const volatile LAS int* pp_, int G, int c) {
+        pp = pp_; nt = K / BK; T.init(pp[NE], N / BM, G, c); A = (const char*)A_; Bt = (const char*)Bt_;
+        tstepA = (size_t)BM * lda * 2; tstepB = (size_t)BM * ldb * 2; hstepB = (size_t)HALF * ldb * 2; estepA = (size_t)S * lda * 2; estepB = (size_t)N * ldb * 2; }
     __device__ __forceinline__ bool next(int i, Unit& u) const {
         int pm, pn; if (!T.map(i, pm, pn)) return false;
         int e = 0;
 #pragma unroll
         for (int j = 1; j < NE; ++j) e += (pm >= pp[j]) ? 1 : 0;
-        u.pm = pm; u.pn = pn; u.kind = 0; u.aux = e; u.a = A + (size_t)pm * tstepA; u.b0 = Bt + (size_t)e * estepB + (size_t)pn * tstepB; u.b1 = u.b0 + hstepB; return true; }
+        u.pm = pm; u.pn = pn; u.kind = 0; u.aux = e; u.nt = nt; u.pad = 0;
+        u.a = A + (size_t)e * estepA + (size_t)(pm - pp[e]) * tstepA; u.b0 = Bt + (size_t)e * estepB + (size_t)pn * tstepB; u.b1 = u.b0 + hstepB; return true; }
+};
+constexpr int KSPLIT = 4;
+struct SchedMoeDown {
+    TileOrder T, T2; const char* A; const char* Bt; size_t tstepA, tstepB, hstepB, estepB, kslice; const volatile LAS int* pp; int nt, NF, nfu, G, c;
+    __device__ __forceinline__ void init(const bf16* A_, int lda, const bf16* Bt_, int ldb, int N, int K, const volatile LAS int* pp_, int G_, int c_) {
+        pp = pp_; nt = K / BK; G = G_; c = c_; const int np = pp[NE], nN = N / BM;
+        NF = ((np * nN) / G) * G / nN; if (NF > np) NF = np; nfu = NF * nN;
+        T.init(NF, nN, G, c); T2.init(np - NF, nN * KSPLIT, G, c); A = (const char*)A_; Bt = (const char*)Bt_;
+        tstepA = (size_t)BM * lda * 2; tstepB = (size_t)BM * ldb * 2; hstepB = (size_t)HALF * ldb * 2; estepB = (size_t)N * ldb * 2; kslice = (size_t)(K / KSPLIT) * 2; }
+    __device__ __forceinline__ bool next(int i, Unit& u) const {
+        int pm, pn, q = 0, n = nt;
+        const int r1 = (nfu + G - 1) / G;
+        if (i < r1) { if (!T.map(i, pm, pn)) return false; }
+        else { int pn4; if (!T2.map(i - r1, pm, pn4)) return false; pm += NF; pn = pn4 / KSPLIT; q = pn4 % KSPLIT; n = nt / KSPLIT; }
+        int e = 0;
+#pragma unroll
+        for (int j = 1; j < NE; ++j) e += (pm >= pp[j]) ? 1 : 0;
+        u.pm = pm; u.pn = pn; u.kind = (i < r1) ? 0 : 1 + q; u.aux = e; u.nt = n; u.pad = 0;
+        u.a = A + (size_t)pm * tstepA + (size_t)q * kslice; u.b0 = Bt + (size_t)e * estepB + (size_t)pn * tstepB + (size_t)q * kslice; u.b1 = u.b0 + hstepB; return true; }
 };
 
 typedef const f32x4 (&AccRef)[2][2][4][2];
@@ -341,6 +363,24 @@
                     for (int n = 0; n < 2; ++n) { f32x4 o = acc[ai][bj][m][n];
                         if (X) { const f32x4 x = *(const f32x4*)(X + off + bj * HALF + n * 16); o = o + x * ALPHA; }
                         *(f32x4*)(Y + off + bj * HALF + n * 16) = o; } }
+    }
+};
+struct EpiMoeDown {
+    static constexpr bool PERM = false;
+    float* YS; float* YS2; int NF, pad;
+    __device__ __forceinline__ void operator()(AccRef acc, const Unit& u, int wr, int wc, int fr, int fq) const {
+        const int col0 = u.pn * BM + wc * 32 + 4 * fq;
+        float* base; int row0;
+        if (u.kind <= 1) { base = YS; row0 = u.pm * BM + wr * 64 + fr; }
+        else { base = YS2 + (size_t)(u.kind - 2) * (8 * BM) * D; row0 = (u.pm - NF) * BM + wr * 64 + fr; }
+#pragma unroll
+        for (int ai = 0; ai < 2; ++ai)
+#pragma unroll
+            for (int m = 0; m < 4; ++m) { const size_t off = (size_t)(row0 + ai * HALF + m * 16) * D + col0;
+#pragma unroll
+                for (int bj = 0; bj < 2; ++bj)
+#pragma unroll
+                    for (int n = 0; n < 2; ++n) *(f32x4*)(base + off + bj * HALF + n * 16) = acc[ai][bj][m][n]; }
     }
 };
 struct EpiSwiGlu {
@@ -614,18 +654,32 @@
 }
 
 template <int MODE, bool ROUTE>
-__device__ __forceinline__ void ln_phase(Frame& F, const float* __restrict__ Y, const float* __restrict__ X1, const float* __restrict__ YS, const int* __restrict__ tinfo, const float* __restrict__ tw,
-                                         const float* __restrict__ g, const float* __restrict__ b, float* __restrict__ XF, bf16* __restrict__ XBo, const float* __restrict__ Wr, int* cnt, int* tinfo_o, float* tw_o) {
+__device__ __forceinline__ void ln_phase(Frame& F, const float* __restrict__ Y, const float* __restrict__ X1, const float* __restrict__ YS, const float* __restrict__ YS2, const int* __restrict__ tinfo, const float* __restrict__ tw,
+                                         const float* __restrict__ g, const float* __restrict__ b, float* __restrict__ XF, bf16* __restrict__ XBo, const float* __restrict__ Wr, int* cnt, int* tinfo_o, float* tw_o, bf16* __restrict__ XG) {
     const int gw = F.vcu * NWAVES + F.wave, NGW = F.G * NWAVES, lane = F.lane;
     for (int row = gw; row < S; row += NGW) {
         f32x4 v[8];
         if (MODE == 1) {
             const int e0 = tinfo[row * 4 + 0], p0 = tinfo[row * 4 + 1], e1 = tinfo[row * 4 + 2], p1 = tinfo[row * 4 + 3];
             const int r0 = 256 * (int)F.MISC[16 + e0] + p0, r1 = 256 * (int)F.MISC[16 + e1] + p1;
+            const int np = (int)F.MISC[16 + NE], rs = 256 * ((((np * (D / 256)) / F.G) * F.G) / (D / 256));
             const float w0 = tw[row * 2], w1 = tw[row * 2 + 1];
             const f32x4* x = (const f32x4*)(X1 + (size_t)row * D); const f32x4* y0 = (const f32x4*)(YS + (size_t)r0 * D); const f32x4* y1 = (const f32x4*)(YS + (size_t)r1 * D);
-#pragma unroll
-            for (int j = 0; j < 8; ++j) v[j] = x[lane + 64 * j] * ALPHA + (y0[lane + 64 * j] * w0 + y1[lane + 64 * j] * w1);
+            f32x4 a0[8], a1[8];
+#pragma unroll
+            for (int j = 0; j < 8; ++j) { a0[j] = y0[lane + 64 * j]; a1[j] = y1[lane + 64 * j]; }
+            if (r0 >= rs) {
+#pragma unroll
+                for (int q = 0; q < 3; ++q) { const f32x4* yq = (const f32x4*)(YS2 + ((size_t)q * 2048 + (r0 - rs)) * D);
+#pragma unroll
+                    for (int j = 0; j < 8; ++j) a0[j] = a0[j] + yq[lane + 64 * j]; } }
+            if (r1 >= rs) {
+#pragma unroll
+                for (int q = 0; q < 3; ++q) { const f32x4* yq = (const f32x4*)(YS2 + ((size_t)q * 2048 + (r1 - rs)) * D);
+#pragma unroll
+                    for (int j = 0; j < 8; ++j) a1[j] = a1[j] + yq[lane + 64 * j]; } }
+#pragma unroll
+            for (int j = 0; j < 8; ++j) v[j] = x[lane + 64 * j] * ALPHA + (a0[j] * w0 + a1[j] * w1);
         } else {
             const f32x4* y = (const f32x4*)(Y + (size_t)row * D);
 #pragma unroll
@@ -648,7 +702,7 @@
             float acc[NE];
 #pragma unroll
             for (int e = 0; e < NE; ++e) acc[e] = 0.f;
-#pragma unroll
+#pragma unroll 2
             for (int j = 0; j < 8; ++j)
 #pragma unroll
                 for (int i = 0; i < 4; ++i) { const int d = 4 * (lane + 64 * j) + i; const float xv = v[j][i];
@@ -657,18 +711,23 @@
                     acc[4] = fmaf(xv, w1[0], acc[4]); acc[5] = fmaf(xv, w1[1], acc[5]); acc[6] = fmaf(xv, w1[2], acc[6]); acc[7] = fmaf(xv, w1[3], acc[7]); }
 #pragma unroll
             for (int e = 0; e < NE; ++e) acc[e] = wave_sum(acc[e]);
+            int i0 = 0, i1 = 0, q0 = 0, q1 = 0;
             if (lane == 0) {
-                int i0 = 0; float l0 = acc[0];
+                float l0 = acc[0];
 #pragma unroll
                 for (int e = 1; e < NE; ++e) if (acc[e] > l0) { l0 = acc[e]; i0 = e; }
-                int i1 = -1; float l1 = -3.4e38f;
+                i1 = -1; float l1 = -3.4e38f;
 #pragma unroll
                 for (int e = 0; e < NE; ++e) if (e != i0 && acc[e] > l1) { l1 = acc[e]; i1 = e; }
                 const float e1 = expf(l1 - l0), w0 = 1.f / (1.f + e1), w1 = e1 / (1.f + e1);
-                const int p0 = atomicAdd(&cnt[i0], 1), p1 = atomicAdd(&cnt[i1], 1);
-                tinfo_o[row * 4 + 0] = i0; tinfo_o[row * 4 + 1] = p0; tinfo_o[row * 4 + 2] = i1; tinfo_o[row * 4 + 3] = p1;
+                q0 = atomicAdd(&cnt[i0], 1); q1 = atomicAdd(&cnt[i1], 1);
+                tinfo_o[row * 4 + 0] = i0; tinfo_o[row * 4 + 1] = q0; tinfo_o[row * 4 + 2] = i1; tinfo_o[row * 4 + 3] = q1;
                 tw_o[row * 2] = w0; tw_o[row * 2 + 1] = w1;
             }
+            i0 = __builtin_amdgcn_readfirstlane(i0); i1 = __builtin_amdgcn_readfirstlane(i1); q0 = __builtin_amdgcn_readfirstlane(q0); q1 = __builtin_amdgcn_readfirstlane(q1);
+            u32x2* d0 = (u32x2*)(XG + ((size_t)i0 * S + q0) * D); u32x2* d1 = (u32x2*)(XG + ((size_t)i1 * S + q1) * D);
+#pragma unroll
+            for (int j = 0; j < 8; ++j) { u32x2 w; w.x = cvt_pk_bf16(v[j][0], v[j][1]); w.y = cvt_pk_bf16(v[j][2], v[j][3]); d0[lane + 64 * j] = w; d1[lane + 64 * j] = w; }
         }
     }
 }
@@ -678,19 +737,14 @@
         F.MISC[16 + NE] = (unsigned)acc; }
     __syncthreads();
 }
-__device__ __forceinline__ void gather_phase(Frame& F, const bf16* __restrict__ X1B, const int* __restrict__ tinfo, bf16* __restrict__ XG) {
-    const int gw = F.vcu * NWAVES + F.wave, NGW = F.G * NWAVES, lane = F.lane;
-    for (int it = gw; it < 2 * S; it += NGW) {
-        const int t = it >> 1, k = it & 1;
-        const int e = tinfo[t * 4 + 2 * k], pos = tinfo[t * 4 + 2 * k + 1];
-        const int row = 256 * (int)F.MISC[16 + e] + pos;
-        const u32x4* src = (const u32x4*)(X1B + (size_t)t * D); u32x4* dst = (u32x4*)(XG + (size_t)row * D);
-#pragma unroll
-        for (int j = 0; j < 4; ++j) dst[lane + 64 * j] = src[lane + 64 * j];
-    }
-}
 
 constexpr int N_PHASES = 18;
+#ifndef PH_ENABLE
+#define PH_ENABLE 0x3FFFFu
+#endif
+#ifndef DUP_MASK
+#define DUP_MASK 0u
+#endif
 __global__ void __launch_bounds__(NTHREADS, 2) mega(Params p) {
     extern __shared__ __attribute__((aligned(16))) unsigned char lds_raw[];
     Frame F;
@@ -705,79 +759,72 @@
     const int lo = p.ph_lo, hi = p.ph_hi;
     XcdBarrier bar; bar.bar = (unsigned*)(ws + WS_CTL) + CW_BAR + p.li * XCD_BAR_WORDS; bar.x = 0; bar.st = nullptr;
     if (hi - lo > 1) bar = xcd_barrier_post((unsigned*)(ws + WS_CTL) + CW_BAR + p.li * XCD_BAR_WORDS, F.MISC + 8);
-#ifndef PH_ENABLE
-#define PH_ENABLE 0x3FFFFu
-#endif
-#define IN(k) ((((unsigned)PH_ENABLE >> ((k) % 32)) & 1u) && lo <= (k) && (k) < hi)
+#define IN(k) ((((unsigned)PH_ENABLE >> (k)) & 1u) && lo <= (k) && (k) < hi)
 #define SEAM(k) do { if (IN(k) && IN((k) + 1)) xcd_barrier(bar); } while (0)
+#define PHASE(k, ...) do { if (IN(k)) { __VA_ARGS__; } if ((((unsigned)DUP_MASK >> (k)) & 1u) && IN(k)) { __VA_ARGS__; } SEAM(k); } while (0)
 
     int* cnt = (int*)(ws + WS_CTL) + CW_CNT; int* tinfo = (int*)(ws + WS_TINFO); float* tw = (float*)(ws + WS_TW);
     bf16* XB = (bf16*)(ws + WS_XB); float* XC = (float*)(ws + WS_XC); float* X1 = (float*)(ws + WS_X1); bf16* X1B = (bf16*)(ws + WS_X1B);
-    float* Y = (float*)(ws + WS_Y); bf16* XG = (bf16*)(ws + WS_XG); float* YS = (float*)(ws + WS_YS);
+    float* Y = (float*)(ws + WS_Y); bf16* XG = (bf16*)(ws + WS_XG); float* YS = (float*)(ws + WS_YS); float* YS2 = (float*)(ws + WS_YS2);
     bf16* P = (bf16*)(ws + WS_P); bf16* AO = (bf16*)(ws + WS_AO); bf16* SO = (bf16*)(ws + WS_SO); float* T = (float*)(ws + WS_T); bf16* MG = (bf16*)(ws + WS_MG);
     bf16* H = (bf16*)(ws + WS_H);
     const int bx = (int)blockIdx.x;
 
-    if (IN(0)) { p0_convert(F, p); } SEAM(0);
-
-#define COMMON_PHASES(layer) do { \
-        const int pb = 1 + 8 * layer; \
-        const float* xres = layer == 0 ? p.in[0] : XC; \
-        if (IN(pb + 0)) { \
-            pg8::SchedPlain Sc; Sc.init(XB, D, (const bf16*)(ws + WS_WIN) + (size_t)layer * DIN * D, D, S, DIN, F.G, bx); \
-            pg8::EpiProj E{P, p.in[2] + layer * 2 * D}; \
-            pg8::gemm_phase<pg8::EpiProj, pg8::SchedPlain>(F.lds, D, D, D, Sc, E); \
-        } SEAM(pb + 0); \
-        if (IN(pb + 1)) { \
-            if (p.sub & 1) for (int u = F.vcu; u < NH * (S / 256); u += F.G) att::attn_unit(P, AO, u / (S / 256), u % (S / 256), F.lds, F.tid, F.wave, F.lane); \
-            if (p.sub & 2) for (int u = F.vcu; u < (S / 128) * NG; u += F.G) \
-                att::sgu_unit(P, SO, p.in[3] + (size_t)layer * NG * 128 * 128, p.in[4] + layer * NG * 128, p.in[5] + layer * SBW, p.in[6] + layer * SBW, u >> 3, u & 7, F.lds, F.tid, F.wave, F.lane); \
-        } SEAM(pb + 1); \
-        if (IN(pb + 2)) { \
-            pg8::SchedTwoSeg Sc; Sc.init(AO, SO, SBW, (const bf16*)(ws + WS_WA) + (size_t)layer * D * SBW, (const bf16*)(ws + WS_WB) + (size_t)layer * D * SBW, SBW, S, D, F.G, bx); \
-            pg8::EpiBranch E{T, MG, P}; \
-            pg8::gemm_phase<pg8::EpiBranch, pg8::SchedTwoSeg>(F.lds, SBW, SBW, SBW, Sc, E); \
-        } SEAM(pb + 2); \
-        if (IN(pb + 3)) { \
-            pg8::SchedPlain Sc; Sc.init(MG, D, (const bf16*)(ws + WS_WOUT) + (size_t)layer * D * D, D, S, D, F.G, bx); \
-            pg8::EpiResid E{Y, xres}; \
-            pg8::gemm_phase<pg8::EpiResid, pg8::SchedPlain>(F.lds, D, D, D, Sc, E); \
-        } SEAM(pb + 3); \
-    } while (0)
-    COMMON_PHASES(0);
-
-            if (IN(5)) { ln_phase<0, false>(F, Y, nullptr, nullptr, nullptr, nullptr, p.in[10], p.in[11], X1, X1B, nullptr, nullptr, nullptr, nullptr); } SEAM(5);
-            if (IN(6)) {
-                pg8::SchedPlain Sc; Sc.init(X1B, D, (const bf16*)(ws + WS_W13D), D, S, 2 * FF_D, F.G, bx);
-                pg8::EpiSwiGlu E{H, FF_D};
-                pg8::gemm_phase<pg8::EpiSwiGlu, pg8::SchedPlain>(F.lds, D, D, D, Sc, E);
-            } SEAM(6);
-            if (IN(7)) {
-                pg8::SchedPlain Sc; Sc.init(H, FF_D, (const bf16*)(ws + WS_W2D), FF_D, S, D, F.G, bx);
-                pg8::EpiResid E{Y, X1};
-                pg8::gemm_phase<pg8::EpiResid, pg8::SchedPlain>(F.lds, FF_D, FF_D, FF_D, Sc, E);
-            } SEAM(7);
-            if (IN(8)) { ln_phase<0, false>(F, Y, nullptr, nullptr, nullptr, nullptr, p.in[19], p.in[20], XC, XB, nullptr, nullptr, nullptr, nullptr); } SEAM(8);
-    COMMON_PHASES(1);
-
-            if (IN(13)) { ln_phase<0, true>(F, Y, nullptr, nullptr, nullptr, nullptr, p.in[10] + D, p.in[11] + D, X1, X1B, p.in[15], cnt, tinfo, tw); } SEAM(13);
-            if (IN(14)) { moe_table(F, cnt); gather_phase(F, X1B, tinfo, XG); } SEAM(14);
-            if (IN(15)) {
-                moe_table(F, cnt);
-                pg8::SchedMoe Sc; Sc.init(XG, D, (const bf16*)(ws + WS_W13E), D, 2 * FF_E, (const volatile LAS int*)(F.MISC + 16), F.G, bx);
-                pg8::EpiSwiGlu E{H, FF_E};
-                pg8::gemm_phase<pg8::EpiSwiGlu, pg8::SchedMoe>(F.lds, D, D, D, Sc, E);
-            } SEAM(15);
-            if (IN(16)) {
-                moe_table(F, cnt);
-                pg8::SchedMoe Sc; Sc.init(H, FF_E, (const bf16*)(ws + WS_W2E), FF_E, D, (const volatile LAS int*)(F.MISC + 16), F.G, bx);
-                pg8::EpiResid E{YS, nullptr};
-                pg8::gemm_phase<pg8::EpiResid, pg8::SchedMoe>(F.lds, FF_E, FF_E, FF_E, Sc, E);
-            } SEAM(16);
-            if (IN(17)) { moe_table(F, cnt); ln_phase<1, false>(F, nullptr, X1, YS, tinfo, tw, p.in[19] + D, p.in[20] + D, p.out, nullptr, nullptr, nullptr, nullptr, nullptr); }
-#undef COMMON_PHASES
+#define PH_INPROJ(layer) { \
+        pg8::SchedPlain Sc; Sc.init(XB, D, (const bf16*)(ws + WS_WIN) + (size_t)(layer) * DIN * D, D, S, DIN, D, F.G, bx); \
+        pg8::EpiProj E{P, p.in[2] + (layer) * 2 * D}; \
+        pg8::gemm_phase<pg8::EpiProj, pg8::SchedPlain>(F.lds, D, D, Sc, E); }
+#define PH_MIXER(layer) { \
+        if (p.sub & 1) for (int u = F.vcu; u < NH * (S / 256); u += F.G) att::attn_unit(P, AO, u / (S / 256), u % (S / 256), F.lds, F.tid, F.wave, F.lane); \
+        if (p.sub & 2) for (int u = F.vcu; u < (S / 128) * NG; u += F.G) \
+            att::sgu_unit(P, SO, p.in[3] + (size_t)(layer) * NG * 128 * 128, p.in[4] + (layer) * NG * 128, p.in[5] + (layer) * SBW, p.in[6] + (layer) * SBW, u >> 3, u & 7, F.lds, F.tid, F.wave, F.lane); }
+#define PH_BRANCH(layer) { \
+        pg8::SchedTwoSeg Sc; Sc.init(AO, SO, SBW, (const bf16*)(ws + WS_WA) + (size_t)(layer) * D * SBW, (const bf16*)(ws + WS_WB) + (size_t)(layer) * D * SBW, SBW, S, D, SBW, F.G, bx); \
+        pg8::EpiBranch E{T, MG, P}; \
+        pg8::gemm_phase<pg8::EpiBranch, pg8::SchedTwoSeg>(F.lds, SBW, SBW, Sc, E); }
+#define PH_OUTPROJ(layer) { \
+        pg8::SchedPlain Sc; Sc.init(MG, D, (const bf16*)(ws + WS_WOUT) + (size_t)(layer) * D * D, D, S, D, D, F.G, bx); \
+        pg8::EpiResid E{Y, (layer) == 0 ? p.in[0] : XC}; \
+        pg8::gemm_phase<pg8::EpiResid, pg8::SchedPlain>(F.lds, D, D, Sc, E); }
+#define PH_FFN_UP_D { \
+        pg8::SchedPlain Sc; Sc.init(X1B, D, (const bf16*)(ws + WS_W13D), D, S, 2 * FF_D, D, F.G, bx); \
+        pg8::EpiSwiGlu E{H, FF_D}; \
+        pg8::gemm_phase<pg8::EpiSwiGlu, pg8::SchedPlain>(F.lds, D, D, Sc, E); }
+#define PH_FFN_DOWN_D { \
+        pg8::SchedPlain Sc; Sc.init(H, FF_D, (const bf16*)(ws + WS_W2D), FF_D, S, D, FF_D, F.G, bx); \
+        pg8::EpiResid E{Y, X1}; \
+        pg8::gemm_phase<pg8::EpiResid, pg8::SchedPlain>(F.lds, FF_D, FF_D, Sc, E); }
+#define PH_MOE_UP { \
+        moe_table(F, cnt); \
+        pg8::SchedMoeUp Sc; Sc.init(XG, D, (const bf16*)(ws + WS_W13E), D, 2 * FF_E, D, (const volatile LAS int*)(F.MISC + 16), F.G, bx); \
+        pg8::EpiSwiGlu E{H, FF_E}; \
+        pg8::gemm_phase<pg8::EpiSwiGlu, pg8::SchedMoeUp>(F.lds, D, D, Sc, E); }
+#define PH_MOE_DOWN { \
+        moe_table(F, cnt); \
+        pg8::SchedMoeDown Sc; Sc.init(H, FF_E, (const bf16*)(ws + WS_W2E), FF_E, D, FF_E, (const volatile LAS int*)(F.MISC + 16), F.G, bx); \
+        pg8::EpiMoeDown E{YS, YS2, Sc.NF, 0}; \
+        pg8::gemm_phase<pg8::EpiMoeDown, pg8::SchedMoeDown>(F.lds, FF_E, FF_E, Sc, E); }
+
+    PHASE(0, p0_convert(F, p));
+    PHASE(1, PH_INPROJ(0));
+    PHASE(2, PH_MIXER(0));
+    PHASE(3, PH_BRANCH(0));
+    PHASE(4, PH_OUTPROJ(0));
+    PHASE(5, (ln_phase<0, false>(F, Y, nullptr, nullptr, nullptr, nullptr, nullptr, p.in[10], p.in[11], X1, X1B, nullptr, nullptr, nullptr, nullptr, nullptr)));
+    PHASE(6, PH_FFN_UP_D);
+    PHASE(7, PH_FFN_DOWN_D);
+    PHASE(8, (ln_phase<0, false>(F, Y, nullptr, nullptr, nullptr, nullptr, nullptr, p.in[19], p.in[20], XC, XB, nullptr, nullptr, nullptr, nullptr, nullptr)));
+    PHASE(9, PH_INPROJ(1));
+    PHASE(10, PH_MIXER(1));
+    PHASE(11, PH_BRANCH(1));
+    PHASE(12, PH_OUTPROJ(1));
+    PHASE(13, (ln_phase<0, true>(F, Y, nullptr, nullptr, nullptr, nullptr, nullptr, p.in[10] + D, p.in[11] + D, X1, nullptr, p.in[15], cnt, tinfo, tw, XG)));
+    PHASE(15, PH_MOE_UP);
+    PHASE(16, PH_MOE_DOWN);
+    PHASE(17, { moe_table(F, cnt); ln_phase<1, false>(F, nullptr, X1, YS, YS2, tinfo, tw, p.in[19] + D, p.in[20] + D, p.out, nullptr, nullptr, nullptr, nullptr, nullptr, nullptr); });
 #undef IN
 #undef SEAM
+#undef PHASE
 }
 }
 
@@ -796,7 +843,7 @@
 extern "C" void kernel_launch(void* const* d_in, const int* in_sizes, int n_in, void* d_out, int out_size, void* d_ws, size_t ws_size, hipStream_t stream) {
     static int grid = 0;
     if (grid == 0) {
-        if (n_in != 21 || ws_size < WS_END) { fprintf(stderr, "kernel_launch: unexpected n_in %d / ws %zu (need %zu)\n", n_in, ws_size, (size_t)WS_END); grid = -1; return; }
+        if (n_in != 21 || ws_size < WS_END2) { fprintf(stderr, "kernel_launch: unexpected n_in %d / ws %zu (need %zu)\n", n_in, ws_size, (size_t)WS_END2); grid = -1; return; }
         int dev = 0, cus = 0, per_cu = 0;
         if (hipGetDevice(&dev) != hipSuccess || hipDeviceGetAttribute(&cus, hipDeviceAttributeMultiprocessorCount, dev) != hipSuccess) { grid = -1; return; }
         if (hipFuncSetAttribute((const void*)mk::mega, hipFuncAttributeMaxDynamicSharedMemorySize, mk::LDS_BYTES) != hipSuccess) { fprintf(stderr, "kernel_launch: hipFuncSetAttribute failed\n"); grid = -1; return; }
```

Result: faster. 3.588 ms (-2.6%).
